# Kernel optimization log

Hardware: AMD Instinct MI355X
Metric: run time of the kernel (lower is better)

Reference implementation:

```python
"""Hybrid decoder trunk: DEPTH layers of [pre-RMSNorm -> parallel head groups (RetNet retention | NSA sparse attention | chunked gMLP spatial gating) -> one output projection -> residual] then [pre-RMSNorm -> SwiGLU FFN -> residual].

Inputs: x (BATCH, SEQ, D_MODEL) float32 plus per-layer parameters stacked on a leading DEPTH axis and one T5 relative-bias table (N_BUCKETS, N_NSA) shared by all layers.
Output: (BATCH, SEQ, D_MODEL).
All mixers are causal: position t reads positions <= t only.
"""
import math
import jax, jax.numpy as jnp
from jax import lax
import numpy as np

D_MODEL = 1024
BATCH = 2
SEQ = 8192
DEPTH = 2

HEAD_DIM = 64
N_RET = 6
N_NSA = 6
N_KV = 2
HPG = N_NSA // N_KV
N_GM = 4
GM_DIM = 64
RET_W = N_RET * HEAD_DIM
NSA_W = N_NSA * HEAD_DIM
GM_W = N_GM * GM_DIM
MIX_W = RET_W + NSA_W + GM_W
RET_CHUNK = 128
CMP_LEN = 32
CMP_STRIDE = 16
SEL_BLOCK = 64
N_SEL = 16
WINDOW = 512
Q_BLOCK = 128
GM_CHUNK = 128
N_BUCKETS = 32
MAX_DISTANCE = 128
ROPE_THETA = 10000.0
D_FF = -(-8 * D_MODEL // (3 * 256)) * 256
SPLIT_SIZES = (RET_W, RET_W, RET_W, RET_W, NSA_W, 3 * 2 * N_KV * HEAD_DIM, 3 * N_NSA, 2 * GM_W)
IN_W = sum(SPLIT_SIZES)
EPS = 1e-6
BIG = 1e9
NEG = -1e30


def rms_norm(x, gain=None):
    xf = x.astype(jnp.float32)
    y = xf * lax.rsqrt(jnp.mean(xf * xf, axis=-1, keepdims=True) + EPS)
    if gain is not None:
        y = y * gain.astype(jnp.float32)
    return y.astype(x.dtype)


def rope(x, pos):
    half = x.shape[-1] // 2
    inv = ROPE_THETA ** (-jnp.arange(half, dtype=jnp.float32) / half)
    ang = pos.astype(jnp.float32)[:, None] * inv[None, :]
    cos = jnp.cos(ang)[None, :, None, :]
    sin = jnp.sin(ang)[None, :, None, :]
    x1 = x[..., :half].astype(jnp.float32)
    x2 = x[..., half:].astype(jnp.float32)
    return jnp.concatenate([x1 * cos - x2 * sin, x2 * cos + x1 * sin], axis=-1).astype(x.dtype)


def t5_bucket(dist):
    n = jnp.maximum(dist, 0)
    max_exact = N_BUCKETS // 2
    nf = jnp.maximum(n, 1).astype(jnp.float32)
    large = max_exact + (jnp.log(nf / max_exact) / math.log(MAX_DISTANCE / max_exact)
                         * (N_BUCKETS - max_exact)).astype(jnp.int32)
    large = jnp.minimum(large, N_BUCKETS - 1)
    return jnp.where(n < max_exact, n, large)


def masked_softmax(logits, mask):
    s = jnp.where(mask, logits.astype(jnp.float32), NEG)
    return jax.nn.softmax(s, axis=-1) * mask


def retention(q, k, v, g):
    """RetNet multi-scale retention, chunkwise-recurrent form. q,k,v,g: (B,T,H,d) -> (B,T,H*d)."""
    B, T, H, d = q.shape
    C = RET_CHUNK
    nc = T // C
    f32 = jnp.float32
    to_chunks = lambda a: a.astype(f32).reshape(B, nc, C, H, d).transpose(0, 3, 1, 2, 4)
    qc, kc, vc = to_chunks(q), to_chunks(k * d ** -0.5), to_chunks(v)
    log_gamma = jnp.log(1.0 - 2.0 ** (-5.0 - jnp.arange(H, dtype=f32)))
    idx = jnp.arange(C, dtype=f32)
    diff = idx[:, None] - idx[None, :]
    decay = jnp.where(diff >= 0, jnp.exp(jnp.maximum(diff, 0.0)[None] * log_gamma[:, None, None]), 0.0)
    scores = jnp.einsum('bhcnd,bhcmd->bhcnm', qc, kc) * decay[:, None]
    inner = jnp.einsum('bhcnm,bhcme->bhcne', scores, vc)
    zeta = jnp.exp((C - 1 - idx)[None, :] * log_gamma[:, None])
    xi = jnp.exp((idx + 1)[None, :] * log_gamma[:, None])
    chunk_decay = jnp.exp(C * log_gamma)

    def step(R, kv):
        kt, vt = kv
        R_new = chunk_decay[None, :, None, None] * R + jnp.einsum('bhmd,bhme->bhde', kt * zeta[None, :, :, None], vt)
        return R_new, R

    R0 = jnp.zeros((B, H, d, d), f32)
    _, R_prev = lax.scan(step, R0, (kc.transpose(2, 0, 1, 3, 4), vc.transpose(2, 0, 1, 3, 4)))
    cross = jnp.einsum('bhcnd,cbhde->bhcne', qc, R_prev) * xi[None, :, None, :, None]
    o = (inner + cross).transpose(0, 2, 3, 1, 4).reshape(B, T, H, d)
    o = rms_norm(o) * jax.nn.silu(g.astype(f32))
    return o.reshape(B, T, H * d).astype(q.dtype)


def nsa(q, kv, gates, q_gain, k_gain, cmp_pe, cmp_w1, cmp_w2, rel_bias):
    """Native sparse attention. q (B,T,N_NSA,d); kv (B,T,3,2,N_KV,d) [branch, k/v]; gates (B,T,N_NSA,3)."""
    B, T, _, d = q.shape
    out_dtype = q.dtype
    q = rms_norm(q, q_gain) * d ** -0.5
    q = q.reshape(B, T, N_KV, HPG, d).transpose(0, 2, 3, 1, 4)
    kv = kv.transpose(2, 3, 0, 4, 1, 5)

    n_cmp = (T - CMP_LEN) // CMP_STRIDE + 1
    blk_idx = np.arange(n_cmp)[:, None] * CMP_STRIDE + np.arange(CMP_LEN)[None, :]

    def compress(a, j):
        blocks = a[:, :, blk_idx] + cmp_pe[j]
        flat = blocks.reshape(B, N_KV, n_cmp, CMP_LEN * d)
        return jax.nn.gelu(flat @ cmp_w1[j]) @ cmp_w2[j]

    k_cmp = rms_norm(compress(kv[0, 0], 0), k_gain[0])
    v_cmp = compress(kv[0, 1], 1)
    cmp_end = jnp.asarray(blk_idx[:, -1], jnp.int32)

    n_slc = T // SEL_BLOCK
    n_sel = min(N_SEL, n_slc)
    k_sel = rms_norm(kv[1, 0], k_gain[1]).reshape(B, N_KV, n_slc, SEL_BLOCK, d)
    v_sel = kv[1, 1].reshape(B, N_KV, n_slc, SEL_BLOCK, d)
    cs = np.arange(n_cmp)[:, None] * CMP_STRIDE
    ss = np.arange(n_slc)[None, :] * SEL_BLOCK
    overlap = np.clip(np.minimum(cs + CMP_LEN, ss + SEL_BLOCK) - np.maximum(cs, ss), 0, None) // CMP_STRIDE
    overlap = jnp.asarray(overlap, jnp.float32)

    pad = ((0, 0), (0, 0), (WINDOW, 0), (0, 0))
    k_win = jnp.pad(rms_norm(kv[2, 0], k_gain[2]), pad)
    v_win = jnp.pad(kv[2, 1], pad)

    gates_t = jax.nn.sigmoid(gates.astype(jnp.float32)).reshape(B, T, N_KV, HPG, 3).transpose(0, 2, 3, 1, 4)
    bias_tab = rel_bias.reshape(N_BUCKETS, N_KV, HPG)
    bi = jnp.arange(B)[:, None, None, None]
    gi = jnp.arange(N_KV)[None, :, None, None]
    K_SEL = n_sel * SEL_BLOCK

    def block(i):
        q0 = i * Q_BLOCK
        qb = lax.dynamic_slice_in_dim(q, q0, Q_BLOCK, axis=3)
        t = q0 + jnp.arange(Q_BLOCK, dtype=jnp.int32)

        dist_c = t[:, None] - cmp_end[None, :]
        bias_c = bias_tab[t5_bucket(dist_c)].transpose(2, 3, 0, 1)
        s_c = jnp.einsum('bghqd,bgnd->bghqn', qb, k_cmp) + bias_c
        p_c = masked_softmax(s_c, dist_c >= 0)
        o_c = jnp.einsum('bghqn,bgnd->bghqd', p_c, v_cmp)

        imp = jnp.einsum('bghqn,nj->bgqj', p_c, overlap)
        cur = (t // SEL_BLOCK)[:, None]
        j = jnp.arange(n_slc)[None, :]
        imp = jnp.where((j == 0) | (j == cur) | (j == cur - 1), BIG, imp)
        imp = jnp.where(j > cur, -BIG, imp)
        _, sel = lax.top_k(imp, n_sel)
        ks = k_sel[bi, gi, sel].reshape(B, N_KV, Q_BLOCK, K_SEL, d)
        vs = v_sel[bi, gi, sel].reshape(B, N_KV, Q_BLOCK, K_SEL, d)
        pos = sel[..., None] * SEL_BLOCK + jnp.arange(SEL_BLOCK, dtype=jnp.int32)
        dist_s = (t[None, None, :, None, None] - pos).reshape(B, N_KV, Q_BLOCK, K_SEL)
        bias_s = bias_tab[t5_bucket(dist_s), gi].transpose(0, 1, 4, 2, 3)
        s_s = jnp.einsum('bghqd,bgqkd->bghqk', qb, ks) + bias_s
        p_s = masked_softmax(s_s, (dist_s >= 0)[:, :, None])
        o_s = jnp.einsum('bghqk,bgqkd->bghqd', p_s, vs)

        kw = lax.dynamic_slice_in_dim(k_win, q0, WINDOW + Q_BLOCK, axis=2)
        vw = lax.dynamic_slice_in_dim(v_win, q0, WINDOW + Q_BLOCK, axis=2)
        s_pos = q0 - WINDOW + jnp.arange(WINDOW + Q_BLOCK, dtype=jnp.int32)
        dist_w = t[:, None] - s_pos[None, :]
        mask_w = (dist_w >= 0) & (dist_w < WINDOW) & (s_pos[None, :] >= 0)
        bias_w = bias_tab[t5_bucket(dist_w)].transpose(2, 3, 0, 1)
        s_w = jnp.einsum('bghqd,bgkd->bghqk', qb, kw) + bias_w
        p_w = masked_softmax(s_w, mask_w)
        o_w = jnp.einsum('bghqk,bgkd->bghqd', p_w, vw)

        g = lax.dynamic_slice_in_dim(gates_t, q0, Q_BLOCK, axis=3)
        return g[..., 0:1] * o_c + g[..., 1:2] * o_s + g[..., 2:3] * o_w

    out = lax.map(block, jnp.arange(T // Q_BLOCK, dtype=jnp.int32))
    return out.transpose(1, 0, 4, 2, 3, 5).reshape(B, T, N_NSA * d).astype(out_dtype)


def spatial_gating(z, ws, b):
    """Chunked causal gMLP spatial gating. z (B,T,2*GM_W) -> (B,T,GM_W)."""
    B, T, _ = z.shape
    nch = T // GM_CHUNK
    z = jax.nn.gelu(z)
    u, v = jnp.split(z, 2, axis=-1)
    v = rms_norm(v.reshape(B, nch, GM_CHUNK, N_GM, GM_DIM))
    causal = jnp.tril(jnp.ones((GM_CHUNK, GM_CHUNK), ws.dtype))
    sv = jnp.einsum('gts,bcsgd->bctgd', ws * causal, v) + b.T[None, None, :, :, None]
    return (u.reshape(B, nch, GM_CHUNK, N_GM, GM_DIM) * sv).reshape(B, T, GM_W)


def setup_inputs(seed: int = 0) -> dict:
    key = jax.random.key(seed)
    ks = jax.random.split(key, 16)
    f32 = jnp.float32
    nrm = lambda k, shape, scale: jax.random.normal(k, shape, f32) * scale
    return {
        "x": nrm(ks[0], (BATCH, SEQ, D_MODEL), 1.0),
        "attn_norm": 1.0 + nrm(ks[1], (DEPTH, D_MODEL), 0.02),
        "w_in": nrm(ks[2], (DEPTH, D_MODEL, IN_W), D_MODEL ** -0.5),
        "w_out": nrm(ks[3], (DEPTH, MIX_W, D_MODEL), MIX_W ** -0.5),
        "nsa_q_gain": 1.0 + nrm(ks[4], (DEPTH, HEAD_DIM), 0.02),
        "nsa_k_gain": 1.0 + nrm(ks[5], (DEPTH, 3, HEAD_DIM), 0.02),
        "cmp_pe": nrm(ks[6], (DEPTH, 2, CMP_LEN, HEAD_DIM), 0.1),
        "cmp_w1": nrm(ks[7], (DEPTH, 2, CMP_LEN * HEAD_DIM, HEAD_DIM), (CMP_LEN * HEAD_DIM) ** -0.5),
        "cmp_w2": nrm(ks[8], (DEPTH, 2, HEAD_DIM, HEAD_DIM), HEAD_DIM ** -0.5),
        "gm_ws": nrm(ks[9], (DEPTH, N_GM, GM_CHUNK, GM_CHUNK), GM_CHUNK ** -0.5),
        "gm_b": 1.0 + nrm(ks[10], (DEPTH, N_GM, GM_CHUNK), 0.02),
        "ffn_norm": 1.0 + nrm(ks[11], (DEPTH, D_MODEL), 0.02),
        "w_gate_up": nrm(ks[12], (DEPTH, D_MODEL, 2 * D_FF), D_MODEL ** -0.5),
        "w_down": nrm(ks[13], (DEPTH, D_FF, D_MODEL), D_FF ** -0.5),
        "rel_bias": nrm(ks[14], (N_BUCKETS, N_NSA), 0.5),
    }


def reference(x, attn_norm, w_in, w_out, nsa_q_gain, nsa_k_gain, cmp_pe, cmp_w1, cmp_w2,
              gm_ws, gm_b, ffn_norm, w_gate_up, w_down, rel_bias):
    B, T, _ = x.shape
    pos = jnp.arange(T, dtype=jnp.int32)
    split_points = [int(s) for s in np.cumsum(SPLIT_SIZES)[:-1]]
    for l in range(DEPTH):
        h = rms_norm(x, attn_norm[l])
        proj = h @ w_in[l]
        r_q, r_k, r_v, r_g, n_q, n_kv, n_g, gm_z = jnp.split(proj, split_points, axis=-1)
        hs = (B, T, N_RET, HEAD_DIM)
        ret_o = retention(rope(r_q.reshape(hs), pos), rope(r_k.reshape(hs), pos),
                          r_v.reshape(hs), r_g.reshape(hs))
        nsa_o = nsa(n_q.reshape(B, T, N_NSA, HEAD_DIM),
                    n_kv.reshape(B, T, 3, 2, N_KV, HEAD_DIM),
                    n_g.reshape(B, T, N_NSA, 3),
                    nsa_q_gain[l], nsa_k_gain[l], cmp_pe[l], cmp_w1[l], cmp_w2[l], rel_bias)
        gm_o = spatial_gating(gm_z, gm_ws[l], gm_b[l])
        mix = jnp.concatenate([ret_o, nsa_o.astype(ret_o.dtype), gm_o.astype(ret_o.dtype)], axis=-1)
        x = x + (mix @ w_out[l]).astype(x.dtype)
        h = rms_norm(x, ffn_norm[l])
        gate, up = jnp.split(h @ w_gate_up[l], 2, axis=-1)
        x = x + ((jax.nn.silu(gate) * up) @ w_down[l]).astype(x.dtype)
    return x
```

## Files before the change

### kernel.hip

```cpp
#include <hip/hip_runtime.h>
#include <hip/hip_cooperative_groups.h>
#include <stdint.h>
#include <stdio.h>
namespace cg = cooperative_groups;
namespace pg8 {
#define PG8_LAS __attribute__((address_space(3)))
typedef unsigned short bf16_t;
typedef short bf16x8 __attribute__((ext_vector_type(8)));
typedef float f32x4 __attribute__((ext_vector_type(4)));
typedef unsigned u32x4 __attribute__((ext_vector_type(4)));
constexpr int BM = 256, BK = 64, HALF = 128, HTB = HALF * BK * 2  , STAGE_BYTES = 8 * HTB, NXCD = 8, WGM = 8;

__host__ __device__ __forceinline__ int lds_byte(int r, int c) { const int st = (r >> 4) * 2 + (c >> 5), rr = r & 15, cc = c & 31, ob = rr * 64 + cc * 2; return st * 1024 + (ob ^ (((ob >> 9) & 1) << 5)); }
__host__ __device__ __forceinline__ void stage_rc(int b, int& R, int& C) { const int st = b / 1024, sb = b % 1024, swz = sb ^ (((sb >> 9) & 1) << 5); R = (st >> 1) * 16 + swz / 64; C = (st & 1) * 32 + (swz % 64) / 2; }
__host__ __device__ __forceinline__ int perm32(int rho) { const int n = rho >> 4, i = rho & 15; return 8 * (i >> 2) + 4 * n + (i & 3); }

struct Unit { int pm, pn; };
struct Gemm { const bf16_t* A; const bf16_t* Bt; int M, N, K; };

struct StaticOrder {
    int nM, nN, nwg, G, c;
    __host__ __device__ void init(int M, int N, int G_, int c_) { nM = M / BM; nN = N / BM; nwg = nM * nN; G = G_; c = c_; }
    __host__ __device__ bool next(int i, Unit& u) const {
        const long L = (long)i * G + c; if (L >= nwg) return false;
        int wgid = (int)L; { const int q = nwg / NXCD, r = nwg % NXCD, xcd = wgid % NXCD, off = wgid / NXCD; wgid = (xcd < r ? xcd * (q + 1) : r * (q + 1) + (xcd - r) * q) + off; }
        const int nig = WGM * nN, gid = wgid / nig, fm = gid * WGM, gsz = (nM - fm) < WGM ? (nM - fm) : WGM;
        u.pm = fm + ((wgid % nig) % gsz); u.pn = (wgid % nig) / gsz; return true;
    }
    __device__ __forceinline__ void a_ready(const Unit&) const {}
    __device__ __forceinline__ void done(const Unit&) const {}
};

struct OneUnit {
    int pm, pn; bool have;
    __host__ __device__ bool next(int i, Unit& u) const { if (i > 0 || !have) return false; u.pm = pm; u.pn = pn; return true; }
    __device__ __forceinline__ void a_ready(const Unit&) const {}
    __device__ __forceinline__ void done(const Unit&) const {}
};
__device__ __forceinline__ unsigned cvt_pk_bf16(float lo, float hi) { unsigned r; asm volatile("v_cvt_pk_bf16_f32 %0, %1, %2" : "=v"(r) : "v"(lo), "v"(hi)); return r; }
typedef float f32x2 __attribute__((ext_vector_type(2)));
template <class Epi, class Sched, bool ALIGN_EPI = false, bool SP2 = false>
__device__ __forceinline__ void gemm_phase(PG8_LAS unsigned char* lds, const Gemm g, const Sched& S, const Epi& E, const int tid) {
    const int wid = __builtin_amdgcn_readfirstlane(tid >> 6), lane = tid & 63, wr = wid >> 2, wc = wid & 3, fr = lane & 15, fq = lane >> 4;
    const int K = g.K, nt = K / BK;
    unsigned voffA[2], voffB[2];
#pragma unroll
    for (int i = 0; i < 2; ++i) { int R, C; stage_rc(tid * 16 + i * 8192, R, C); const int Rb = Epi::PERM ? ((R & ~31) + perm32(R & 31)) : R;
        voffA[i] = (unsigned)(R * K + C) * 2u; voffB[i] = (unsigned)(Rb * K + C) * 2u; }
    const size_t kstep = (size_t)(BK * 2);
    const size_t hstep = (size_t)HALF * K * 2;
    const size_t tstep = 2 * hstep;
    const unsigned ldsw = (unsigned)wid * 1024u;
    const int aoff = lds_byte(wr * 64 + fr, fq * 8), boff = lds_byte(wc * 32 + fr, fq * 8);
#define PG8_SA(b, h) (((b) * 2 + (h)) * HTB)
#define PG8_SB(b, h) ((4 + (b) * 2 + (h)) * HTB)
#define PG8_STAGE(bufoff, gbase, voff) do { _Pragma("unroll") for (int _i = 0; _i < 2; ++_i) \
        __builtin_amdgcn_global_load_lds((const unsigned*)((const char*)(gbase) + (voff)[_i]), (PG8_LAS unsigned*)(lds + (bufoff) + ldsw + _i * 8192), 16, 0, 0); } while (0)
#define PG8_LDA(dst, b, h) do { _Pragma("unroll") for (int m = 0; m < 4; ++m) _Pragma("unroll") for (int k = 0; k < 2; ++k) dst[m][k] = *(const PG8_LAS bf16x8*)(lds + PG8_SA(b, h) + aoff + m * 2048 + k * 1024); } while (0)
#define PG8_LDB(dst, b, h) do { _Pragma("unroll") for (int n = 0; n < 2; ++n) _Pragma("unroll") for (int k = 0; k < 2; ++k) dst[n][k] = *(const PG8_LAS bf16x8*)(lds + PG8_SB(b, h) + boff + n * 2048 + k * 1024); } while (0)
#define PG8_MMA(ai, bj, At, Bt) do { __builtin_amdgcn_s_setprio(1); _Pragma("unroll") for (int m = 0; m < 4; ++m) _Pragma("unroll") for (int n = 0; n < 2; ++n) _Pragma("unroll") for (int k = 0; k < 2; ++k) \
        acc[ai][bj][m][n] = __builtin_amdgcn_mfma_f32_16x16x32_bf16(Bt[n][k], At[m][k], acc[ai][bj][m][n], 0, 0, 0); __builtin_amdgcn_s_setprio(0); } while (0)
#define PG8_WAIT_V(n) asm volatile("s_waitcnt vmcnt(" #n ")" ::: "memory")
#define PG8_WAIT_L(n) asm volatile("s_waitcnt lgkmcnt(" #n ")" ::: "memory")
#define PG8_BAR __builtin_amdgcn_s_barrier()
#define PG8_SCHED __builtin_amdgcn_sched_barrier(0)
    Unit cur, nxt; int ui = 0;
    if (!S.next(0, cur)) return;
    f32x4 acc[2][2][4][2];
#pragma unroll
    for (int a = 0; a < 2; ++a)
#pragma unroll
        for (int b = 0; b < 2; ++b)
#pragma unroll
            for (int m = 0; m < 4; ++m)
#pragma unroll
                for (int n = 0; n < 2; ++n) acc[a][b][m][n] = (f32x4){0.f, 0.f, 0.f, 0.f};
    bf16x8 At[4][2], B0[2][2], B1[2][2];
    const char* cA = (const char*)g.A + (size_t)cur.pm * tstep; const char* cB = (const char*)g.Bt + (size_t)cur.pn * tstep;
    S.a_ready(cur);
    if constexpr (SP2) {
        PG8_STAGE(PG8_SB(0, 0), cB, voffB); PG8_STAGE(PG8_SB(0, 1), cB + hstep, voffB); PG8_STAGE(PG8_SA(0, 0), cA, voffA); PG8_STAGE(PG8_SA(0, 1), cA + hstep, voffA);
        if (wr == 1) PG8_BAR;
        PG8_WAIT_V(2); PG8_BAR;
        PG8_STAGE(PG8_SB(1, 0), cB + kstep, voffB); PG8_STAGE(PG8_SA(1, 0), cA + kstep, voffA); PG8_STAGE(PG8_SB(1, 1), cB + hstep + kstep, voffB);
        PG8_WAIT_V(6); PG8_BAR;
    } else {
        PG8_STAGE(PG8_SB(0, 0), cB, voffB); PG8_STAGE(PG8_SA(0, 0), cA, voffA); PG8_STAGE(PG8_SB(0, 1), cB + hstep, voffB); PG8_STAGE(PG8_SA(0, 1), cA + hstep, voffA);
        if (wr == 1) PG8_BAR;
        PG8_WAIT_V(4); PG8_BAR;
        PG8_STAGE(PG8_SB(1, 0), cB + kstep, voffB); PG8_STAGE(PG8_SA(1, 0), cA + kstep, voffA); PG8_STAGE(PG8_SB(1, 1), cB + hstep + kstep, voffB);
        PG8_WAIT_V(6); PG8_BAR;
    }
    for (;;) {
        const bool has_next = S.next(ui + 1, nxt);
        const char* nA = has_next ? (const char*)g.A + (size_t)nxt.pm * tstep : cA; const char* nB = has_next ? (const char*)g.Bt + (size_t)nxt.pn * tstep : cB;
        for (int t = 0; t < nt; t += 2) {
            const bool last = (t == nt - 2);
            const char* a1 = cA + (size_t)(t + 1) * kstep;
            const char* a2 = last ? nA : cA + (size_t)(t + 2) * kstep; const char* b2 = last ? nB : cB + (size_t)(t + 2) * kstep;
            const char* a3 = a2 + kstep; const char* b3 = b2 + kstep;
            if (last && has_next) S.a_ready(nxt);
            if constexpr (SP2) {
            PG8_LDB(B0, 0, 0); PG8_LDB(B1, 0, 1); PG8_SCHED; PG8_LDA(At, 0, 0); PG8_STAGE(PG8_SA(1, 1), a1 + hstep, voffA);
            PG8_WAIT_V(8); PG8_WAIT_L(0); PG8_BAR; PG8_MMA(0, 0, At, B0); PG8_MMA(0, 1, At, B1); PG8_BAR; PG8_SCHED;
            PG8_LDA(At, 0, 1); PG8_STAGE(PG8_SB(0, 0), b2, voffB); PG8_STAGE(PG8_SB(0, 1), b2 + hstep, voffB); PG8_STAGE(PG8_SA(0, 0), a2, voffA);
            PG8_WAIT_V(8); PG8_WAIT_L(0); PG8_BAR; PG8_MMA(1, 0, At, B0); PG8_MMA(1, 1, At, B1); PG8_BAR; PG8_SCHED;
            PG8_LDB(B0, 1, 0); PG8_LDB(B1, 1, 1); PG8_SCHED; PG8_LDA(At, 1, 0); PG8_STAGE(PG8_SA(0, 1), a2 + hstep, voffA);
            PG8_WAIT_V(8); PG8_WAIT_L(0); PG8_BAR; PG8_MMA(0, 0, At, B0); PG8_MMA(0, 1, At, B1); PG8_BAR; PG8_SCHED;
            PG8_LDA(At, 1, 1); PG8_STAGE(PG8_SB(1, 0), b3, voffB); PG8_STAGE(PG8_SB(1, 1), b3 + hstep, voffB); PG8_STAGE(PG8_SA(1, 0), a3, voffA);
            PG8_WAIT_V(8); PG8_WAIT_L(0); PG8_BAR; PG8_MMA(1, 0, At, B0); PG8_MMA(1, 1, At, B1); PG8_BAR; PG8_SCHED;
            } else {
            PG8_LDB(B0, 0, 0); PG8_SCHED; PG8_LDA(At, 0, 0); PG8_STAGE(PG8_SA(1, 1), a1 + hstep, voffA);
            PG8_WAIT_L(8); PG8_BAR; PG8_WAIT_L(0); PG8_MMA(0, 0, At, B0); PG8_BAR; PG8_SCHED;
            PG8_LDB(B1, 0, 1); PG8_STAGE(PG8_SB(0, 0), b2, voffB);
            PG8_BAR; PG8_WAIT_L(0); PG8_MMA(0, 1, At, B1); PG8_BAR;
            PG8_LDA(At, 0, 1); PG8_STAGE(PG8_SA(0, 0), a2, voffA);
            PG8_BAR; PG8_WAIT_L(0); PG8_MMA(1, 0, At, B0); PG8_BAR; PG8_SCHED;
            PG8_STAGE(PG8_SB(0, 1), b2 + hstep, voffB);
            PG8_WAIT_V(6); PG8_BAR; PG8_MMA(1, 1, At, B1); PG8_BAR;
            PG8_LDB(B0, 1, 0); PG8_SCHED; PG8_LDA(At, 1, 0); PG8_STAGE(PG8_SA(0, 1), a2 + hstep, voffA);
            PG8_WAIT_L(8); PG8_BAR; PG8_WAIT_L(0); PG8_MMA(0, 0, At, B0); PG8_BAR; PG8_SCHED;
            PG8_LDB(B1, 1, 1); PG8_STAGE(PG8_SB(1, 0), b3, voffB);
            PG8_BAR; PG8_WAIT_L(0); PG8_MMA(0, 1, At, B1); PG8_BAR;
            PG8_LDA(At, 1, 1); PG8_STAGE(PG8_SA(1, 0), a3, voffA);
            PG8_BAR; PG8_WAIT_L(0); PG8_MMA(1, 0, At, B0); PG8_BAR; PG8_SCHED;
            PG8_STAGE(PG8_SB(1, 1), b3 + hstep, voffB);
            PG8_WAIT_V(6); PG8_BAR; PG8_MMA(1, 1, At, B1); PG8_BAR;
            }
        }
        if constexpr (ALIGN_EPI) { if (wr == 0) PG8_BAR; }
        if constexpr (!Epi::AFTER_DRAIN) { E(acc, cur, wr, wc, fr, fq); S.done(cur); }
        if (!has_next) break;
#pragma unroll
        for (int a = 0; a < 2; ++a)
#pragma unroll
            for (int b = 0; b < 2; ++b)
#pragma unroll
                for (int m = 0; m < 4; ++m)
#pragma unroll
                    for (int n = 0; n < 2; ++n) acc[a][b][m][n] = (f32x4){0.f, 0.f, 0.f, 0.f};
        cur = nxt; cA = nA; cB = nB; ++ui;
        if constexpr (ALIGN_EPI) { if (wr == 1) PG8_BAR; }
    }
    PG8_WAIT_V(0);
    if constexpr (!ALIGN_EPI) { if (wr == 0) PG8_BAR; }
    PG8_BAR;
    if constexpr (Epi::AFTER_DRAIN) { E.fused(acc, cur, wr, wc, fr, fq, lds, wid, lane); S.done(cur); }
#undef PG8_SA
#undef PG8_SB
#undef PG8_STAGE
#undef PG8_LDA
#undef PG8_LDB
#undef PG8_MMA
#undef PG8_WAIT_V
#undef PG8_WAIT_L
#undef PG8_BAR
#undef PG8_SCHED
}
}

#ifndef PG8_SP2
#define PG8_SP2 true
#endif
#ifndef PG8_ALIGN
#define PG8_ALIGN true
#endif

typedef unsigned short bf16_t;
typedef float f32x4 __attribute__((ext_vector_type(4)));
typedef unsigned u32x4 __attribute__((ext_vector_type(4)));
#define LAS __attribute__((address_space(3)))

#define T_ 8192
#define M_ 16384
#define D_ 1024
#define INW 3218
#define NPROJ 3328
#define DFF 2816
#define EPS 1e-6f
#define NTHR 512

struct Cx { int tid, bid, G, wv; };
__device__ __forceinline__ int lane_id() { int l; asm volatile("v_mbcnt_lo_u32_b32 %0, -1, 0\n\tv_mbcnt_hi_u32_b32 %0, -1, %0" : "=v"(l)); return l; }
__device__ __forceinline__ void hand_publish(unsigned* cnt) { asm volatile("s_waitcnt vmcnt(0)" ::: "memory"); __hip_atomic_fetch_add(cnt, 1u, __ATOMIC_RELAXED, __HIP_MEMORY_SCOPE_AGENT); }
__device__ __forceinline__ void hand_wait(unsigned* cnt, unsigned need) { unsigned sp = 0; while (__hip_atomic_load(cnt, __ATOMIC_RELAXED, __HIP_MEMORY_SCOPE_AGENT) < need) { __builtin_amdgcn_s_sleep(4); if (++sp > (1u << 22)) break; }
  asm volatile("" ::: "memory"); }
struct P {
  const float *x, *attn_norm, *w_in, *w_out, *q_gain, *k_gain, *cmp_pe, *cmp_w1, *cmp_w2, *gm_ws, *gm_b, *ffn_norm, *w_gu, *w_down, *rel_bias;
  float* out; unsigned char* ws;
};

constexpr size_t MiB = 1u << 20;
constexpr size_t OFF_HB = 0;
constexpr size_t OFF_ACT = 0;
constexpr size_t OFF_MIX = 100 * MiB;
constexpr size_t OFF_GATES = 132 * MiB;
constexpr size_t OFF_KC = 134 * MiB;
constexpr size_t OFF_VC = 134 * MiB + 512 * 1024;
constexpr size_t OFF_RS = 135 * MiB;
constexpr size_t OFF_ROPE = 148 * MiB;
constexpr size_t OFF_WIN = 152 * MiB;
constexpr size_t OFF_WO = 165 * MiB;
constexpr size_t OFF_WGU = 169 * MiB;
constexpr size_t OFF_WD = 191 * MiB;
constexpr size_t OFF_XB = 204 * MiB;
constexpr size_t OFF_SSQ = 236 * MiB;
constexpr size_t OFF_SELQ = 237 * MiB;
constexpr size_t OFF_CTR = 238 * MiB;
constexpr size_t OFF_BAR = 238 * MiB + 65536;
constexpr size_t OFF_RT = 239 * MiB;
constexpr size_t OFF_W1T = 245 * MiB;
constexpr size_t OFF_C1 = 246 * MiB;
constexpr size_t OFF_WSB = 246 * MiB + 65536;
constexpr size_t OFF_W2F = 247 * MiB + 65536;
constexpr size_t OFF_BTAB = 247 * MiB;

constexpr int LDS_BYTES = 147456;

__device__ __forceinline__ float bf2f(bf16_t v) { return __uint_as_float(((unsigned)v) << 16); }
__device__ __forceinline__ bf16_t f2bf(float f) { unsigned u = __float_as_uint(f); u += 0x7fffu + ((u >> 16) & 1u); return (bf16_t)(u >> 16); }
__device__ __forceinline__ unsigned pk2(float lo, float hi) { unsigned r; asm("v_cvt_pk_bf16_f32 %0, %1, %2" : "=v"(r) : "v"(lo), "v"(hi)); return r; }
__device__ __forceinline__ float gelu_tanh(float x) { const float y = -2.3022082f * (x + 0.044715f * x * x * x); return x * __builtin_amdgcn_rcpf(1.f + __builtin_amdgcn_exp2f(y)); }
__device__ __forceinline__ void div2(float n0, float d0, float n1, float d1, float& q0, float& q1) { const float r = __builtin_amdgcn_rcpf(d0 * d1); q0 = n0 * d1 * r; q1 = n1 * d0 * r; }
__device__ __forceinline__ void gelu2(float& a, float& b) {
  const float ea = fminf(__builtin_amdgcn_exp2f(-2.3022082f * (a + 0.044715f * a * a * a)), 1e15f), eb = fminf(__builtin_amdgcn_exp2f(-2.3022082f * (b + 0.044715f * b * b * b)), 1e15f);
  div2(a, 1.f + ea, b, 1.f + eb, a, b); }
__device__ __forceinline__ float sigmoidf(float x) { return __builtin_amdgcn_rcpf(1.f + __builtin_amdgcn_exp2f(-1.4426950408889634f * x)); }
#define rsqrtf(x) __builtin_amdgcn_rsqf(x)
__device__ __forceinline__ float wave_sum(float v) {
#pragma unroll
  for (int o = 1; o < 64; o <<= 1) v += __shfl_xor(v, o);
  return v;
}
__device__ __forceinline__ float wave_max(float v) {
#pragma unroll
  for (int o = 1; o < 64; o <<= 1) v = fmaxf(v, __shfl_xor(v, o));
  return v;
}
__device__ __forceinline__ int t5_bucket(int n) {
  if (n < 16) return n;
  int b = 16;
  b += (n >= 19); b += (n >= 21); b += (n >= 24); b += (n >= 27); b += (n >= 31); b += (n >= 35); b += (n >= 40); b += (n >= 46);
  b += (n >= 52); b += (n >= 59); b += (n >= 67); b += (n >= 77); b += (n >= 87); b += (n >= 99); b += (n >= 113);
  return b;
}
#define WSYNC() do { __builtin_amdgcn_fence(__ATOMIC_RELEASE, "wavefront"); __builtin_amdgcn_wave_barrier(); __builtin_amdgcn_fence(__ATOMIC_ACQUIRE, "wavefront"); } while (0)

__device__ __forceinline__ int proj_col0(int g) { return (g < 42) ? 64 * g : 2706 + 64 * (g - 42); }
__device__ __forceinline__ float row_rstd(const float* ssq, int row, int fq) {
  const f32x4 s = *(const f32x4*)(ssq + (size_t)row * 16 + 4 * fq);
  float t = (s[0] + s[1]) + (s[2] + s[3]);
  t += __shfl_xor(t, 16); t += __shfl_xor(t, 32);
  return rsqrtf(t * (1.f / D_) + EPS);
}
struct EpiProj {
  static constexpr bool PERM = true, AFTER_DRAIN = false;
  const float* ssq; bf16_t* HB; float* gates; const float2* rope; const float* q_gain; const float* k_gain;
  template <int TYPE>
  __device__ __forceinline__ void rows(const f32x4 (&acc)[2][2][4][2], const pg8::Unit& u, int wr, int fr, int fq, int gidx, float sc, float dec_l2, const float* gn_) const {
    const float* __restrict__ ssq = this->ssq; const float2* __restrict__ rope = this->rope; const float* __restrict__ gn = gn_;
    bf16_t* __restrict__ HB = this->HB; float* __restrict__ gates = this->gates;
    float gv[2][8];
    if (TYPE == 2) {
#pragma unroll
      for (int bj = 0; bj < 2; ++bj)
#pragma unroll
        for (int i = 0; i < 8; ++i) gv[bj][i] = gn[32 * bj + 8 * fq + i] * sc;
    }
#pragma unroll
    for (int ai = 0; ai < 2; ++ai)
#pragma unroll
      for (int m = 0; m < 4; ++m) {
        const int row = u.pm * 256 + ai * 128 + wr * 64 + m * 16 + fr;
        const float rstd = row_rstd(ssq, row, fq);
        float v[2][8];
#pragma unroll
        for (int bj = 0; bj < 2; ++bj)
#pragma unroll
          for (int n = 0; n < 2; ++n)
#pragma unroll
            for (int e = 0; e < 4; ++e) v[bj][4 * n + e] = acc[ai][bj][m][n][e] * rstd;
        if (TYPE == 0) {
          const float2* tb = rope + (size_t)(row & (T_ - 1)) * 32 + 8 * fq;
          const float scr = sc * __builtin_amdgcn_exp2f((float)(row & 127) * dec_l2);
#pragma unroll
          for (int i = 0; i < 8; ++i) { const float2 cs = tb[i]; const float x1 = v[0][i], x2 = v[1][i]; v[0][i] = (x1 * cs.x - x2 * cs.y) * scr; v[1][i] = (x2 * cs.x + x1 * cs.y) * scr; }
        }
        if (TYPE == 3 || TYPE == 4) {
#pragma unroll
          for (int bj = 0; bj < 2; ++bj)
#pragma unroll
            for (int i = 0; i < 8; i += 2) gelu2(v[bj][i], v[bj][i + 1]);
        }
        if (TYPE == 2 || TYPE == 4) {
          float ss = 0.f;
#pragma unroll
          for (int bj = 0; bj < 2; ++bj)
#pragma unroll
            for (int i = 0; i < 8; ++i) ss += v[bj][i] * v[bj][i];
          ss += __shfl_xor(ss, 16); ss += __shfl_xor(ss, 32);
          const float rs = rsqrtf(ss * (1.f / 64.f) + EPS);
#pragma unroll
          for (int bj = 0; bj < 2; ++bj)
#pragma unroll
            for (int i = 0; i < 8; ++i) v[bj][i] = (TYPE == 2) ? v[bj][i] * rs * gv[bj][i] : v[bj][i] * rs;
        }
        if (TYPE == 5) {
          float* gp = gates + (size_t)row * 24 + 8 * fq;
#pragma unroll
          for (int i = 0; i < 8; ++i) if (8 * fq + i < 18) gp[i] = sigmoidf(v[0][i]);
        } else {
          bf16_t* dst = HB + ((size_t)gidx * M_ + row) * 64 + 8 * fq;
#pragma unroll
          for (int bj = 0; bj < 2; ++bj) { u32x4 w; w.x = pk2(v[bj][0], v[bj][1]); w.y = pk2(v[bj][2], v[bj][3]); w.z = pk2(v[bj][4], v[bj][5]); w.w = pk2(v[bj][6], v[bj][7]); *(u32x4*)(dst + 32 * bj) = w; }
        }
      }
  }
  __device__ __forceinline__ void operator()(const f32x4 (&acc)[2][2][4][2], const pg8::Unit& u, int wr, int wc, int fr_in, int fq_in) const {
    int fr = fr_in, fq = fq_in; asm volatile("" : "+v"(fr), "+v"(fq));
    const int gidx = u.pn * 4 + wc;
    if (gidx > 50) return;
    if (gidx < 12) { const float lg2 = log2f(1.f - exp2f(-5.f - (float)(gidx % 6))); rows<0>(acc, u, wr, fr, fq, gidx, (gidx >= 6) ? 0.125f : 1.f, (gidx >= 6) ? -lg2 : lg2, nullptr); }
    else if (gidx < 24) rows<1>(acc, u, wr, fr, fq, gidx, 1.f, 0.f, nullptr);
    else if (gidx < 30) rows<2>(acc, u, wr, fr, fq, gidx, 0.125f * 1.4426950408889634f, 0.f, q_gain);
    else if (gidx == 34 || gidx == 35) rows<2>(acc, u, wr, fr, fq, gidx, 1.f, 0.f, k_gain + 64);
    else if (gidx == 38 || gidx == 39) rows<2>(acc, u, wr, fr, fq, gidx, 1.f, 0.f, k_gain + 128);
    else if (gidx < 42) rows<1>(acc, u, wr, fr, fq, gidx, 1.f, 0.f, nullptr);
    else if (gidx < 46) rows<3>(acc, u, wr, fr, fq, gidx, 1.f, 0.f, nullptr);
    else if (gidx < 50) rows<4>(acc, u, wr, fr, fq, gidx, 1.f, 0.f, nullptr);
    else rows<5>(acc, u, wr, fr, fq, gidx, 1.f, 0.f, nullptr);
  }
};
struct EpiRes {
  static constexpr bool PERM = true, AFTER_DRAIN = false;
  const float* xin32; float* xout32; bf16_t* xb; float* ssq;
  template <bool IN32, bool OUT32>
  __device__ __forceinline__ void rows(const f32x4 (&acc)[2][2][4][2], const pg8::Unit& u, int wr, int wc, int fr, int fq) const {
#pragma unroll
    for (int ai = 0; ai < 2; ++ai)
#pragma unroll
      for (int m = 0; m < 4; ++m) {
        const int row = u.pm * 256 + ai * 128 + wr * 64 + m * 16 + fr;
        float ss = 0.f;
#pragma unroll
        for (int bj = 0; bj < 2; ++bj) {
          const size_t o = (size_t)row * D_ + u.pn * 256 + bj * 128 + wc * 32 + 8 * fq;
          f32x4 x0, x1;
          if (IN32) { x0 = *(const f32x4*)(xin32 + o); x1 = *(const f32x4*)(xin32 + o + 4); }
          else { const u32x4 w = *(const u32x4*)(xb + o); x0 = (f32x4){__uint_as_float(w.x << 16), __uint_as_float(w.x & 0xffff0000u), __uint_as_float(w.y << 16), __uint_as_float(w.y & 0xffff0000u)};
                 x1 = (f32x4){__uint_as_float(w.z << 16), __uint_as_float(w.z & 0xffff0000u), __uint_as_float(w.w << 16), __uint_as_float(w.w & 0xffff0000u)}; }
          const f32x4 y0 = x0 + acc[ai][bj][m][0], y1 = x1 + acc[ai][bj][m][1];
          if (OUT32) { *(f32x4*)(xout32 + o) = y0; *(f32x4*)(xout32 + o + 4) = y1; }
          else { u32x4 w; w.x = pk2(y0[0], y0[1]); w.y = pk2(y0[2], y0[3]); w.z = pk2(y1[0], y1[1]); w.w = pk2(y1[2], y1[3]); *(u32x4*)(xb + o) = w;
            ss += (y0[0] * y0[0] + y0[1] * y0[1]) + (y0[2] * y0[2] + y0[3] * y0[3]) + (y1[0] * y1[0] + y1[1] * y1[1]) + (y1[2] * y1[2] + y1[3] * y1[3]); }
        }
        if (!OUT32) { ss += __shfl_xor(ss, 16); ss += __shfl_xor(ss, 32);
          if (fq == 0) ssq[(size_t)row * 16 + u.pn * 4 + wc] = ss; }
      }
  }
  __device__ __forceinline__ void operator()(const f32x4 (&acc)[2][2][4][2], const pg8::Unit& u, int wr, int wc, int fr_in, int fq_in) const {
    int fr = fr_in, fq = fq_in; asm volatile("" : "+v"(fr), "+v"(fq));
    if (xin32) rows<true, false>(acc, u, wr, wc, fr, fq); else if (xout32) rows<false, true>(acc, u, wr, wc, fr, fq); else rows<false, false>(acc, u, wr, wc, fr, fq);
  }
};
struct EpiGU {
  static constexpr bool PERM = true, AFTER_DRAIN = false;
  const float* ssq; bf16_t* act;
  __device__ __forceinline__ void operator()(const f32x4 (&acc)[2][2][4][2], const pg8::Unit& u, int wr, int wc, int fr_in, int fq_in) const {
    int fr = fr_in, fq = fq_in; asm volatile("" : "+v"(fr), "+v"(fq));
    const float* __restrict__ ssq = this->ssq; bf16_t* __restrict__ act = this->act;
#pragma unroll
    for (int ai = 0; ai < 2; ++ai)
#pragma unroll
      for (int m = 0; m < 4; ++m) {
        const int row = u.pm * 256 + ai * 128 + wr * 64 + m * 16 + fr;
        const float rstd = row_rstd(ssq, row, fq);
        float a[8];
#pragma unroll
        for (int n = 0; n < 2; ++n)
#pragma unroll
          for (int e = 0; e < 4; e += 2) { const float g0 = acc[ai][0][m][n][e] * rstd, u0 = acc[ai][1][m][n][e] * rstd, g1 = acc[ai][0][m][n][e + 1] * rstd, u1 = acc[ai][1][m][n][e + 1] * rstd;
            const float e0 = fminf(__builtin_amdgcn_exp2f(-1.4426950408889634f * g0), 1e15f), e1 = fminf(__builtin_amdgcn_exp2f(-1.4426950408889634f * g1), 1e15f);
            div2(g0 * u0, 1.f + e0, g1 * u1, 1.f + e1, a[4 * n + e], a[4 * n + e + 1]); }
        u32x4 w; w.x = pk2(a[0], a[1]); w.y = pk2(a[2], a[3]); w.z = pk2(a[4], a[5]); w.w = pk2(a[6], a[7]);
        *(u32x4*)(act + (size_t)row * DFF + u.pn * 128 + wc * 32 + 8 * fq) = w;
      }
  }
};

__device__ __forceinline__ void transpose_item(const float* W, int K, int ldw, const float* gain, bf16_t* WT, int v0, int src0, int nvalid, int k0, LAS float* scr, int lane) {
  const int col = lane & 31;
  float wv[32];
#pragma unroll
  for (int i = 0; i < 32; ++i) { const int kk = 2 * i + (lane >> 5); wv[i] = (col < nvalid) ? W[(size_t)(k0 + kk) * ldw + src0 + col] : 0.f; }
#pragma unroll
  for (int i = 0; i < 32; ++i) { const int kk = 2 * i + (lane >> 5); scr[kk * 33 + col] = gain ? wv[i] * gain[k0 + kk] : wv[i]; }
  asm volatile("s_waitcnt lgkmcnt(0)" ::: "memory");
  const int c = lane & 7;
#pragma unroll
  for (int j = 0; j < 4; ++j) { const int n = (lane >> 3) + 8 * j; const LAS float* s = scr + (8 * c) * 33 + n;
    u32x4 o; o.x = pk2(s[0 * 33], s[1 * 33]); o.y = pk2(s[2 * 33], s[3 * 33]); o.z = pk2(s[4 * 33], s[5 * 33]); o.w = pk2(s[6 * 33], s[7 * 33]);
    *(u32x4*)(WT + (size_t)(v0 + n) * K + k0 + 8 * c) = o; }
  asm volatile("s_waitcnt lgkmcnt(0)" ::: "memory");
}
__device__ __forceinline__ void convert_weights(const P& p, LAS unsigned char* lds, int wave, int lane, int gw, int NGW, int it0, int it1) {
  LAS float* scr = (LAS float*)(lds + wave * 16384);
  for (int it = it0 + gw; it < it1; it += NGW) {
    const int layer = it / 6400; int r = it % 6400;
    if (r < 1664) {
      const int vb = r >> 4, kb = r & 15, v0 = vb * 32, pn = v0 >> 8, bj = (v0 >> 7) & 1, wc = (v0 >> 5) & 3, g = pn * 4 + wc;
      int src0 = 0, nvalid = 32;
      if (g < 50) src0 = proj_col0(g) + 32 * bj; else if (g == 50 && bj == 0) { src0 = 2688; nvalid = 18; } else nvalid = 0;
      transpose_item(p.w_in + (size_t)layer * D_ * INW, D_, INW, p.attn_norm + layer * D_, (bf16_t*)(p.ws + OFF_WIN) + (size_t)layer * NPROJ * D_, v0, src0, nvalid, kb * 64, scr, lane);
      continue;
    }
    r -= 1664;
    if (r < 512) { const int vb = r >> 4, kb = r & 15;
      transpose_item(p.w_out + (size_t)layer * D_ * D_, D_, D_, nullptr, (bf16_t*)(p.ws + OFF_WO) + (size_t)layer * D_ * D_, vb * 32, vb * 32, 32, kb * 64, scr, lane); continue; }
    r -= 512;
    if (r < 2816) { const int vb = r >> 4, kb = r & 15, v0 = vb * 32, pn = v0 >> 8, bj = (v0 >> 7) & 1, c0 = v0 & 127;
      transpose_item(p.w_gu + (size_t)layer * D_ * 2 * DFF, D_, 2 * DFF, p.ffn_norm + layer * D_, (bf16_t*)(p.ws + OFF_WGU) + (size_t)layer * 2 * DFF * D_, v0, bj * DFF + 128 * pn + c0, 32, kb * 64, scr, lane); continue; }
    r -= 2816;
    { const int vb = r / 44, kb = r % 44;
      transpose_item(p.w_down + (size_t)layer * DFF * D_, DFF, D_, nullptr, (bf16_t*)(p.ws + OFF_WD) + (size_t)layer * D_ * DFF, vb * 32, vb * 32, 32, kb * 64, scr, lane); }
  }
}
__device__ __forceinline__ void ph_prologue(const Cx& cx, const P& p, LAS unsigned char* lds) {
  const int tid = cx.tid, lane = tid & 63, wave = tid >> 6;
  LAS float* scr = (LAS float*)(lds + wave * 16384);
  const int gw = cx.bid * 8 + wave, NGW = cx.G * 8;
  convert_weights(p, lds, wave, lane, gw, NGW, 0, 1664);
  bf16_t* XB = (bf16_t*)(p.ws + OFF_XB); float* ssq = (float*)(p.ws + OFF_SSQ);
  for (int r = gw; r < M_; r += 2 * NGW) {
    const int r2 = r + NGW;
    const f32x4* xa = (const f32x4*)(p.x + (size_t)r * D_); const f32x4* xb2 = (const f32x4*)(p.x + (size_t)((r2 < M_) ? r2 : r) * D_);
    f32x4 va[4], vb[4];
#pragma unroll
    for (int j = 0; j < 4; ++j) { va[j] = xa[lane + 64 * j]; vb[j] = xb2[lane + 64 * j]; }
    float sa = 0.f, sb = 0.f;
#pragma unroll
    for (int j = 0; j < 4; ++j) { sa += (va[j][0] * va[j][0] + va[j][1] * va[j][1]) + (va[j][2] * va[j][2] + va[j][3] * va[j][3]); sb += (vb[j][0] * vb[j][0] + vb[j][1] * vb[j][1]) + (vb[j][2] * vb[j][2] + vb[j][3] * vb[j][3]);
      *(uint2*)(XB + (size_t)r * D_ + (lane + 64 * j) * 4) = make_uint2(pk2(va[j][0], va[j][1]), pk2(va[j][2], va[j][3]));
      if (r2 < M_) *(uint2*)(XB + (size_t)r2 * D_ + (lane + 64 * j) * 4) = make_uint2(pk2(vb[j][0], vb[j][1]), pk2(vb[j][2], vb[j][3])); }
    sa = wave_sum(sa); sb = wave_sum(sb);
    if (lane < 16) { ssq[(size_t)r * 16 + lane] = (lane == 0) ? sa : 0.f; if (r2 < M_) ssq[(size_t)r2 * 16 + lane] = (lane == 0) ? sb : 0.f; }
  }
  if (cx.bid == 0) for (int i = tid; i < 1024; i += NTHR) ((unsigned*)(p.ws + OFF_CTR))[i] = 0u;
  for (int it = gw; it < 256; it += NGW) { const int mj = it >> 6, vb = (it >> 5) & 1, kb = it & 31;
    transpose_item(p.cmp_w1 + (size_t)mj * 2048 * 64, 2048, 64, nullptr, (bf16_t*)(p.ws + OFF_W1T) + (size_t)mj * 64 * 2048, vb * 32, vb * 32, 32, kb * 64, scr, lane); }
  for (int it = gw; it < 256; it += NGW) { const int mj = it >> 6, f = it & 63; const float* w1 = p.cmp_w1 + (size_t)mj * 2048 * 64 + f; const float* pe = p.cmp_pe + (size_t)mj * 2048;
    float a = 0.f; for (int i = lane; i < 2048; i += 64) a += pe[i] * w1[(size_t)i * 64];
    a = wave_sum(a); if (lane == 0) ((float*)(p.ws + OFF_C1))[it] = a; }
  for (int i = cx.bid * NTHR + tid; i < 6 * 768; i += cx.G * NTHR) { const int hd = i / 768, k = i % 768; float v = 0.f;
    if (k < 115) v = (k == 0) ? -1e30f : p.rel_bias[t5_bucket(k - 1) * 6 + hd] * 1.4426950408889634f;
    else if (k >= 128 && k < 642) { const int kk = k - 128; v = (kk == 0 || kk == 513) ? -1e30f : p.rel_bias[t5_bucket(kk - 1) * 6 + hd] * 1.4426950408889634f; }
    ((float*)(p.ws + OFF_BTAB))[i] = v; }
  for (int i = cx.bid * NTHR + tid; i < 4 * 4096; i += cx.G * NTHR) {
    const int mj = i >> 12, jj = i & 7, ln = (i >> 3) & 63, s2 = (i >> 9) & 1, fb = (i >> 10) & 1, eb = (i >> 11) & 1, r32_ = ln & 31, hi_ = ln >> 5;
    ((bf16_t*)(p.ws + OFF_W2F))[i] = f2bf(p.cmp_w2[(size_t)mj * 4096 + (32 * fb + 16 * s2 + 8 * (jj >> 2) + 4 * hi_ + (jj & 3)) * 64 + 32 * eb + r32_]); }
  for (int i = cx.bid * NTHR + tid; i < 2 * 4 * 128 * 128; i += cx.G * NTHR) { const int tt = (i >> 7) & 127, ss = i & 127; ((bf16_t*)(p.ws + OFF_WSB))[i] = (ss <= tt) ? f2bf(p.gm_ws[i]) : (bf16_t)0; }
  float2* tab = (float2*)(p.ws + OFF_ROPE);
  for (int i = cx.bid * NTHR + tid; i < T_ * 32; i += cx.G * NTHR) {
    const int t = i >> 5, k = i & 31;
    const float inv = powf(10000.0f, -(float)k / 32.0f);
    const float ang = (float)t * inv;
    tab[i] = make_float2(cosf(ang), sinf(ang));
  }
}
namespace att {
using bf16x8 = __attribute__((ext_vector_type(8))) short;
using s16x4 = __attribute__((ext_vector_type(4))) short;
using f32x16 = __attribute__((ext_vector_type(16))) float;
constexpr int NW = 8, QBLK = 32, QB = 256, KVBLK = 64;
constexpr int SLOTB = 8192, LDS_K = 0, LDS_V = 3 * SLOTB, LDS_WS = 6 * SLOTB, LDS_OST = LDS_WS + NW * 256, LDS_TAB = LDS_OST + NW * 8192, LDS_SELW = LDS_TAB + 2304, LDS_END = LDS_SELW + NW * 512;
static_assert(LDS_END <= 131072, "attention LDS");
constexpr float NEGBIG = -1e30f;
#define SBAR() __builtin_amdgcn_sched_barrier(0)
#define PIN(x) asm volatile("" : "+v"(x))
#define MFMA(a, b, c) __builtin_amdgcn_mfma_f32_32x32x16_bf16(a, b, c, 0, 0, 0)
#define WAIT_BAR(N) asm volatile("s_waitcnt vmcnt(" #N ") lgkmcnt(0)\n\ts_barrier" ::: "memory")
__device__ __forceinline__ int crow(int r, int hi) { return (r & 3) + 8 * (r >> 2) + 4 * hi; }
__device__ __forceinline__ unsigned cvtpk(float lo, float hi) { unsigned r; asm("v_cvt_pk_bf16_f32 %0, %1, %2" : "=v"(r) : "v"(lo), "v"(hi)); return r; }
__device__ __forceinline__ void glds16(const void* g, unsigned lds_base) {
  unsigned sv; asm volatile("s_mov_b32 %0, m0\n\ts_mov_b32 m0, %2\n\ts_nop 0\n\tglobal_load_lds_dwordx4 %1, off\n\ts_mov_b32 m0, %0" : "=&s"(sv) : "v"(g), "s"(lds_base) : "memory"); }
typedef __attribute__((address_space(3))) const char* lds_cptr;
typedef short v4i16_t __attribute__((ext_vector_type(4)));
__device__ __forceinline__ void kload2(bf16x8* kf, lds_cptr kp, int d0) { kf[2 * d0] = *(const __attribute__((address_space(3))) bf16x8*)(kp + d0 * 2048); kf[2 * d0 + 1] = *(const __attribute__((address_space(3))) bf16x8*)(kp + d0 * 2048 + 512); }
__device__ __forceinline__ s16x4 vtr(lds_cptr p) { return __builtin_bit_cast(s16x4, __builtin_amdgcn_ds_read_tr16_b64_v4i16((__attribute__((address_space(3))) v4i16_t*)p)); }
#define MX3(a, b, c) __builtin_fmaxf(__builtin_fmaxf((a), (b)), (c))
__device__ __forceinline__ float rowmax(const f32x16& p0, const f32x16& p1) {
  float a = MX3(p0[0], p0[1], p1[0]), b = MX3(p0[2], p0[3], p1[1]); a = MX3(a, p1[2], p1[3]);
#pragma unroll
  for (int r = 4; r < 16; r += 4) { a = MX3(a, p0[r], p0[r + 1]); b = MX3(b, p0[r + 2], p0[r + 3]); a = MX3(a, p1[r], p1[r + 1]); b = MX3(b, p1[r + 2], p1[r + 3]); }
  float m = __builtin_fmaxf(a, b); auto rr = __builtin_amdgcn_permlane32_swap(__float_as_uint(m), __float_as_uint(m), false, false);
  return __builtin_fmaxf(__uint_as_float(rr[0]), __uint_as_float(rr[1])); }
template <int S, int IMAX>
__device__ __forceinline__ void bias_hook(f32x16& p0, f32x16& p1, int dl, const __attribute__((address_space(3))) float* tab) {
#pragma unroll
  for (int r = 0; r < 16; ++r) { const int c = (r & 3) + 8 * (r >> 2); const int d0 = dl - S * c, d1 = d0 - 32 * S;
    p0[r] += tab[1 + min(max(d0, -1), IMAX)]; p1[r] += tab[1 + min(max(d1, -1), IMAX)]; } }

template <int MODE>
__device__ __forceinline__ void nsa_pass(const int tid, const bf16_t* Qrows, const bf16_t* __restrict__ Kt0, const bf16_t* __restrict__ Vt0, const int NT, const int dq, const float b31,
                                         const float* gate, char* lds, const bool first, const bool preK = false, const bf16_t* __restrict__ nextK = nullptr) {
  constexpr int S = (MODE == 2) ? 16 : 1, IMAX = (MODE == 1) ? 512 : 113; constexpr float REF = 8.f;
  const int lane = tid & 63, r32 = lane & 31, hi = lane >> 5; const int wid = __builtin_amdgcn_readfirstlane(tid >> 6);
  const bf16_t* Qw = Qrows + (size_t)(wid * QBLK) * 64;
  const unsigned lds0 = (unsigned)(uintptr_t)lds; float* wsf = (float*)(lds + LDS_WS) + wid * 64;
  const __attribute__((address_space(3))) float* tab = (const __attribute__((address_space(3))) float*)(uintptr_t)(lds0 + LDS_TAB);
  const __attribute__((address_space(3))) unsigned* selw = (const __attribute__((address_space(3))) unsigned*)(uintptr_t)(lds0 + LDS_SELW + wid * 512);
  const bf16_t* ksrc = Kt0 + (size_t)lane * 64 + wid * 8;
  const bf16_t* vsrc = Vt0 + (size_t)(16 * (wid & 3) + (lane >> 2)) * 64 + (wid >> 2) * 32 + (lane & 3) * 8;
  const unsigned kdst = lds0 + LDS_K + wid * 1024, vdst = lds0 + LDS_V + wid * 1024;
#define DMA_K(t, slot) glds16(ksrc + (size_t)(t) * KVBLK * 64, (unsigned)__builtin_amdgcn_readfirstlane(kdst + (slot)))
#define DMA_V(t, slot) glds16(vsrc + (size_t)(t) * KVBLK * 64, (unsigned)__builtin_amdgcn_readfirstlane(vdst + (slot)))
  const lds_cptr vp0 = (lds_cptr)(uintptr_t)lds0 + LDS_V + ((lane >> 4) & 1) * 32 + (lane & 3) * 8 + (4 * hi + ((lane & 15) >> 2)) * 64;
  const lds_cptr kp0 = (lds_cptr)(uintptr_t)lds0 + LDS_K + hi * 1024 + r32 * 16;
  if (!preK) { DMA_K(0, 0); DMA_V(0, 0); DMA_K(1, SLOTB); } else { DMA_V(0, 0); }
  bf16x8 qr[4];
#pragma unroll
  for (int d0 = 0; d0 < 4; ++d0) qr[d0] = *reinterpret_cast<const bf16x8*>(&Qw[(size_t)r32 * 64 + d0 * 16 + hi * 8]);
  float l_reg = 0.f; f32x16 o[2]; o[0] = f32x16{}; o[1] = f32x16{};
  f32x16 zero16 = f32x16{}; PIN(zero16);
  const int qrel = wid * QBLK + r32;
  const int dlq = dq + qrel - S * 4 * hi;
  f32x16 pA0, pA1, pB0, pB1; bf16x8 kf[8]; s16x4 vlo[8], vhi[8]; u32x4 pw0, pw1, pw2, pw3;
  int sl_prev = 0, sl_cur = 0, sl_next = SLOTB;
#define ROT() do { sl_prev = sl_cur; sl_cur = sl_next; sl_next = (sl_next == 2 * SLOTB) ? 0 : sl_next + SLOTB; } while (0)
#define EX(v) __builtin_amdgcn_exp2f((v) + nmh)
#define SELBIT(t) ((MODE == 0) ? (((selw[(t)] >> r32) & 1u) != 0u) : true)
  if (!preK) { DMA_K(2, 2 * SLOTB); WAIT_BAR(3); } else { WAIT_BAR(1); }
  _Pragma("unroll") for (int d0 = 0; d0 < 4; ++d0) kload2(kf, kp0, d0);
  pA0 = MFMA(kf[0], qr[0], zero16); pA1 = MFMA(kf[1], qr[0], zero16); pA0 = MFMA(kf[2], qr[1], pA0); pA1 = MFMA(kf[3], qr[1], pA1);
  pA0 = MFMA(kf[4], qr[2], pA0); pA1 = MFMA(kf[5], qr[2], pA1); pA0 = MFMA(kf[6], qr[3], pA0); pA1 = MFMA(kf[7], qr[3], pA1);
  { const bool band0 = (MODE != 0) || (NT < 8);
    if (band0) bias_hook<S, IMAX>(pA0, pA1, dlq, tab);
    const float bc = band0 ? 0.f : b31; const bool sb = SELBIT(0);
    const float nmh = sb ? bc - REF : NEGBIG;
#pragma unroll
    for (int r = 0; r < 16; ++r) { pA0[r] = EX(pA0[r]); pA1[r] = EX(pA1[r]); } }
  WAIT_BAR(0);
  DMA_K(3, 0); DMA_V(1, SLOTB); ROT();
  _Pragma("unroll") for (int d0 = 0; d0 < 4; ++d0) kload2(kf, kp0 + sl_cur, d0);
  WAIT_BAR(2);
#define PKW(P, i) cvtpk(P[i], P[i + 1])
#define PAF(k) __builtin_bit_cast(bf16x8, pw##k)
#define VFR(i) (bf16x8){vlo[i][0], vlo[i][1], vlo[i][2], vlo[i][3], vhi[i][0], vhi[i][1], vhi[i][2], vhi[i][3]}
#define VRD(i) do { vlo[i] = vtr(vp_ + (((i) >> 2) * 4096 + ((i) & 3) * 1024)); vhi[i] = vtr(vp_ + (((i) >> 2) * 4096 + ((i) & 3) * 1024 + 512)); } while (0)
#define KRD(G, d0) do { if (G) { kload2(kf, kp0 + sl_next, d0); SBAR(); } } while (0)
#define GAPA(MF, a0, a1, a2, a3, W0, W1, PW) do { MF; sacc += a0; sacc += a1; sacc += a2; sacc += a3; W0; W1; PIN(PW); PIN(sacc); SBAR(); } while (0)
#define GAPB(MF, X, i) do { MF; X[i] = EX(X[i]); X[i + 1] = EX(X[i + 1]); X[i + 2] = EX(X[i + 2]); X[i + 3] = EX(X[i + 3]); PIN(X); SBAR(); } while (0)
#define STEP(C0, C1, P0, P1, t, MASK, GK, GV, GL) do { SBAR(); \
    const lds_cptr vp_ = vp0 + sl_prev; \
    VRD(0); SBAR(); float sacc = P0[0] + P0[1]; \
                    GAPA(C0 = MFMA(kf[0], qr[0], zero16), P0[2], P0[3], P0[4], P0[5],     pw0[0] = PKW(P0, 0),  pw0[1] = PKW(P0, 2),  pw0); \
    VRD(4); SBAR(); GAPA(C1 = MFMA(kf[1], qr[0], zero16), P0[6], P0[7], P0[8], P0[9],     pw0[2] = PKW(P0, 4),  pw0[3] = PKW(P0, 6),  pw0); \
    VRD(1); SBAR(); GAPA(C0 = MFMA(kf[2], qr[1], C0),    P0[10], P0[11], P0[12], P0[13], pw1[0] = PKW(P0, 8),  pw1[1] = PKW(P0, 10), pw1); \
    VRD(5); SBAR(); GAPA(C1 = MFMA(kf[3], qr[1], C1),    P0[14], P0[15], P1[0], P1[1],   pw1[2] = PKW(P0, 12), pw1[3] = PKW(P0, 14), pw1); \
    VRD(2); SBAR(); GAPA(C0 = MFMA(kf[4], qr[2], C0),    P1[2], P1[3], P1[4], P1[5],     pw2[0] = PKW(P1, 0),  pw2[1] = PKW(P1, 2),  pw2); \
    VRD(6); SBAR(); GAPA(C1 = MFMA(kf[5], qr[2], C1),    P1[6], P1[7], P1[8], P1[9],     pw2[2] = PKW(P1, 4),  pw2[3] = PKW(P1, 6),  pw2); \
    VRD(3); SBAR(); GAPA(C0 = MFMA(kf[6], qr[3], C0),    P1[10], P1[11], P1[12], P1[13], pw3[0] = PKW(P1, 8),  pw3[1] = PKW(P1, 10), pw3); \
    VRD(7); SBAR(); GAPA(C1 = MFMA(kf[7], qr[3], C1),    P1[14], P1[15], 0.f, 0.f,       pw3[2] = PKW(P1, 12), pw3[3] = PKW(P1, 14), pw3); \
    l_reg += sacc; \
    if (GK) DMA_K((t) + 3, sl_cur); if (GV) DMA_V((t) + 1, sl_next); \
    if (MASK) bias_hook<S, IMAX>(C0, C1, dlq - S * 64 * (t), tab); \
    const float bc_ = (MASK) ? 0.f : b31; const bool sb_ = SELBIT(t); \
    const float nmh = sb_ ? bc_ - REF : NEGBIG; SBAR(); \
    GAPB(o[0] = MFMA(PAF(0), VFR(0), o[0]), C0, 0);              GAPB(o[1] = MFMA(PAF(0), VFR(4), o[1]), C0, 4); \
    KRD(GL, 0); GAPB(o[0] = MFMA(PAF(1), VFR(1), o[0]), C0, 8);  KRD(GL, 1); GAPB(o[1] = MFMA(PAF(1), VFR(5), o[1]), C0, 12); \
    KRD(GL, 2); GAPB(o[0] = MFMA(PAF(2), VFR(2), o[0]), C1, 0);  KRD(GL, 3); GAPB(o[1] = MFMA(PAF(2), VFR(6), o[1]), C1, 4); \
    GAPB(o[0] = MFMA(PAF(3), VFR(3), o[0]), C1, 8);              GAPB(o[1] = MFMA(PAF(3), VFR(7), o[1]), C1, 12); \
    } while (0)
  int t = 1;
  if (MODE == 0) {
    for (; t + 7 < NT; t += 2) {
      STEP(pB0, pB1, pA0, pA1, t, false, true, true, true);     WAIT_BAR(2); ROT();
      STEP(pA0, pA1, pB0, pB1, t + 1, false, true, true, true); WAIT_BAR(2); ROT();
    }
  }
#define ENDW(tt) do { if ((tt) + 3 < NT) { WAIT_BAR(2); } else if ((tt) + 2 < NT) { WAIT_BAR(1); } else { WAIT_BAR(0); } } while (0)
  for (; t + 1 < NT; t += 2) {
    STEP(pB0, pB1, pA0, pA1, t, true, (t + 3 < NT), (t + 1 < NT), (t + 1 < NT));         ENDW(t);     ROT();
    STEP(pA0, pA1, pB0, pB1, t + 1, true, (t + 4 < NT), (t + 2 < NT), (t + 2 < NT));     ENDW(t + 1); ROT();
  }
  if (nextK) { const bf16_t* nk = nextK + (size_t)lane * 64 + wid * 8;
    glds16(nk, (unsigned)__builtin_amdgcn_readfirstlane(kdst)); glds16(nk + 4096, (unsigned)__builtin_amdgcn_readfirstlane(kdst + SLOTB)); glds16(nk + 8192, (unsigned)__builtin_amdgcn_readfirstlane(kdst + 2 * SLOTB)); }
  STEP(pB0, pB1, pA0, pA1, NT - 1, true, false, false, false);
  { float sacc = pB0[0] + pB0[1];
#pragma unroll
    for (int r = 2; r < 16; ++r) sacc += pB0[r];
#pragma unroll
    for (int r = 0; r < 16; ++r) sacc += pB1[r];
    l_reg += sacc;
    pw0 = (u32x4){PKW(pB0, 0), PKW(pB0, 2), PKW(pB0, 4), PKW(pB0, 6)}; pw1 = (u32x4){PKW(pB0, 8), PKW(pB0, 10), PKW(pB0, 12), PKW(pB0, 14)};
    pw2 = (u32x4){PKW(pB1, 0), PKW(pB1, 2), PKW(pB1, 4), PKW(pB1, 6)}; pw3 = (u32x4){PKW(pB1, 8), PKW(pB1, 10), PKW(pB1, 12), PKW(pB1, 14)};
    const lds_cptr vp_ = vp0 + sl_cur; _Pragma("unroll") for (int i = 0; i < 8; ++i) VRD(i);
    o[0] = MFMA(PAF(0), VFR(0), o[0]); o[1] = MFMA(PAF(0), VFR(4), o[1]); o[0] = MFMA(PAF(1), VFR(1), o[0]); o[1] = MFMA(PAF(1), VFR(5), o[1]);
    o[0] = MFMA(PAF(2), VFR(2), o[0]); o[1] = MFMA(PAF(2), VFR(6), o[1]); o[0] = MFMA(PAF(3), VFR(3), o[0]); o[1] = MFMA(PAF(3), VFR(7), o[1]); }
  { auto rr = __builtin_amdgcn_permlane32_swap(__float_as_uint(l_reg), __float_as_uint(l_reg), false, false); l_reg = __uint_as_float(rr[0]) + __uint_as_float(rr[1]); }
  if (hi == 0) wsf[32 + r32] = (l_reg > 0.f) ? gate[(size_t)qrel * 24] / l_reg : 0.f;
  asm volatile("s_waitcnt lgkmcnt(0)" ::: "memory");
  float rli[16];
#pragma unroll
  for (int r = 0; r < 16; ++r) rli[r] = wsf[32 + crow(r, hi)];
  float* stg = (float*)(lds + LDS_OST) + wid * 2048;
  if (first) {
#pragma unroll
    for (int r = 0; r < 16; ++r) { const int orow = crow(r, hi);
#pragma unroll
      for (int d0 = 0; d0 < 2; ++d0) stg[orow * 64 + d0 * 32 + r32] = o[d0][r] * rli[r]; }
  } else {
#pragma unroll
    for (int r = 0; r < 16; ++r) { const int orow = crow(r, hi);
#pragma unroll
      for (int d0 = 0; d0 < 2; ++d0) stg[orow * 64 + d0 * 32 + r32] += o[d0][r] * rli[r]; }
  }
  asm volatile("s_waitcnt lgkmcnt(0)\n\ts_barrier" ::: "memory");
#undef DMA_K
#undef DMA_V
#undef ROT
#undef EX
#undef SELBIT
#undef PKW
#undef PAF
#undef VFR
#undef VRD
#undef KRD
#undef ENDW
#undef GAPA
#undef GAPB
#undef STEP
}
#undef SBAR
#undef PIN
#undef MFMA
#undef WAIT_BAR
#undef MX3
}

#define L2E 1.4426950408889634f
__device__ __forceinline__ void topk_unit(const Cx& cx, const P& p, int layer, int u, char* lds) {
  using att::bf16x8; using att::f32x16;
  const int tid = cx.tid, lane = tid & 63, r32 = lane & 31, hi = lane >> 5, wid = cx.wv, grp = wid & 3, half = wid >> 2;
  const int qb = 63 - (u >> 2), bg = u & 3, b = bg >> 1, g = bg & 1, q0 = qb * 128;
  const int ntile64 = ((((q0 + 127) >> 4) + 1) + 63) >> 6;
  if (tid == 0) hand_wait((unsigned*)(p.ws + OFF_CTR) + 512 + layer * 64 + bg * 16, 16u);
  __syncthreads();
  const bf16_t* KCb = (const bf16_t*)(p.ws + OFF_KC) + (size_t)bg * 512 * 64;
  const unsigned lds0 = (unsigned)(uintptr_t)lds;
  constexpr int L_IMP = 65536, L_LSUM = 131072 + 1024, L_TAB = 139264;
  for (int i = tid; i < ntile64 * 512; i += NTHR) { const int n = i >> 3, c = i & 7; const unsigned long long* q8 = (const unsigned long long*)(KCb + (size_t)n * 64 + c * 8);
    const unsigned long long a = __hip_atomic_load(q8, __ATOMIC_RELAXED, __HIP_MEMORY_SCOPE_AGENT), b2 = __hip_atomic_load(q8 + 1, __ATOMIC_RELAXED, __HIP_MEMORY_SCOPE_AGENT);
    *(u32x4*)(lds + (n >> 6) * 8192 + c * 1024 + (n & 63) * 16) = (u32x4){(unsigned)a, (unsigned)(a >> 32), (unsigned)b2, (unsigned)(b2 >> 32)}; }
  float* tabw = (float*)(lds + L_TAB);
  for (int i = tid; i < 3 * 115; i += NTHR) { const int h = i / 115, k = i % 115; tabw[i] = ((const float*)(p.ws + OFF_BTAB))[(g * 3 + h) * 768 + k]; }
  float* impw = (float*)(lds + L_IMP) + wid * 2048;
#pragma unroll
  for (int s2 = 0; s2 < 32; ++s2) impw[s2 * 64 + lane] = 0.f;
  __syncthreads();
  const __attribute__((address_space(3))) float* tab = (const __attribute__((address_space(3))) float*)(uintptr_t)(lds0 + L_TAB);
  const att::lds_cptr kp0 = (att::lds_cptr)(uintptr_t)lds0 + hi * 1024 + r32 * 16;
  const int tq0 = q0 + grp * 32, t = tq0 + r32, cur = tq0 >> 6;
  const int NT32 = ((tq0 >> 4) + 1 + 31) >> 5;
  const int Th = (NT32 + 1) >> 1, T0 = half ? Th : 0, T1 = half ? NT32 : Th;
  const int nfar = (tq0 - 144) >> 4;
  const int Tnear0 = (nfar >= 31) ? ((nfar - 31) >> 5) + 1 : 0;
  const bf16_t* HB = (const bf16_t*)(p.ws + OFF_HB);
  float b31[3];
#pragma unroll
  for (int h = 0; h < 3; ++h) b31[h] = p.rel_bias[31 * 6 + g * 3 + h] * L2E;
  const int dl0 = t - 31 - 64 * hi;
  f32x16 zero16 = f32x16{}; asm volatile("" : "+v"(zero16));
#define TK_SCORES(T, h, sv) do { const att::lds_cptr kp_ = kp0 + ((T) >> 1) * 8192 + ((T) & 1) * 512; \
    const bf16x8 k0_ = *(const __attribute__((address_space(3))) bf16x8*)(kp_), k1_ = *(const __attribute__((address_space(3))) bf16x8*)(kp_ + 2048), \
                 k2_ = *(const __attribute__((address_space(3))) bf16x8*)(kp_ + 4096), k3_ = *(const __attribute__((address_space(3))) bf16x8*)(kp_ + 6144); \
    sv = __builtin_amdgcn_mfma_f32_32x32x16_bf16(k0_, qr[0], zero16, 0, 0, 0); sv = __builtin_amdgcn_mfma_f32_32x32x16_bf16(k1_, qr[1], sv, 0, 0, 0); \
    sv = __builtin_amdgcn_mfma_f32_32x32x16_bf16(k2_, qr[2], sv, 0, 0, 0); sv = __builtin_amdgcn_mfma_f32_32x32x16_bf16(k3_, qr[3], sv, 0, 0, 0); \
    if ((T) >= Tnear0) { const int dl_ = dl0 - 512 * (T); _Pragma("unroll") for (int r = 0; r < 16; ++r) { const int c_ = (r & 3) + 8 * (r >> 2); sv[r] = __builtin_amdgcn_exp2f(sv[r] + tab[(h) * 115 + 1 + min(max(dl_ - 16 * c_, -1), 113)]); } } \
    else { _Pragma("unroll") for (int r = 0; r < 16; ++r) sv[r] = __builtin_amdgcn_exp2f(sv[r] + b31[h]); } } while (0)
  float U[3][32]; float l[3];
#pragma unroll
  for (int h = 0; h < 3; ++h) {
    const bf16_t* Qh = HB + ((size_t)(24 + g * 3 + h) * M_ + (size_t)b * T_ + tq0) * 64;
    bf16x8 qr[4];
#pragma unroll
    for (int d0 = 0; d0 < 4; ++d0) qr[d0] = *reinterpret_cast<const bf16x8*>(Qh + (size_t)r32 * 64 + d0 * 16 + hi * 8);
    float lh = 0.f, carry = 0.f;
    if (half == 1 && T0 < T1) { f32x16 sv; TK_SCORES(T0 - 1, h, sv); carry = __shfl_xor(sv[15], 32); }
#define TK_FINISH(tt_, sv_) do { float body[4], pt[4], a_ = 0.f; \
        _Pragma("unroll") for (int g4 = 0; g4 < 4; ++g4) { const float s3 = (sv_[4 * g4] + sv_[4 * g4 + 1]) + sv_[4 * g4 + 2]; body[g4] = 2.f * s3 + sv_[4 * g4 + 3]; a_ += s3 + sv_[4 * g4 + 3]; } \
        lh += a_; \
        _Pragma("unroll") for (int k = 0; k < 4; ++k) pt[k] = __shfl_xor(sv_[4 * k + 3], 32); \
        U[h][(tt_) * 4 + 0] = body[0] + (hi ? pt[0] : carry); U[h][(tt_) * 4 + 1] = body[1] + (hi ? pt[1] : pt[0]); \
        U[h][(tt_) * 4 + 2] = body[2] + (hi ? pt[2] : pt[1]); U[h][(tt_) * 4 + 3] = body[3] + (hi ? pt[3] : pt[2]); \
        carry = pt[3]; } while (0)
#pragma unroll
    for (int tp = 0; tp < 4; ++tp) {
      const int T = T0 + 2 * tp;
      if (T + 1 < T1 && T + 1 < Tnear0) {
        const att::lds_cptr ka_ = kp0 + (T >> 1) * 8192 + (T & 1) * 512, kb_ = kp0 + ((T + 1) >> 1) * 8192 + ((T + 1) & 1) * 512;
        f32x16 sa, sb;
        { const bf16x8 a0 = *(const __attribute__((address_space(3))) bf16x8*)(ka_), a1 = *(const __attribute__((address_space(3))) bf16x8*)(ka_ + 2048), a2 = *(const __attribute__((address_space(3))) bf16x8*)(ka_ + 4096), a3 = *(const __attribute__((address_space(3))) bf16x8*)(ka_ + 6144);
          const bf16x8 b0 = *(const __attribute__((address_space(3))) bf16x8*)(kb_), b1 = *(const __attribute__((address_space(3))) bf16x8*)(kb_ + 2048), b2 = *(const __attribute__((address_space(3))) bf16x8*)(kb_ + 4096), b3 = *(const __attribute__((address_space(3))) bf16x8*)(kb_ + 6144);
          sa = __builtin_amdgcn_mfma_f32_32x32x16_bf16(a0, qr[0], zero16, 0, 0, 0); sb = __builtin_amdgcn_mfma_f32_32x32x16_bf16(b0, qr[0], zero16, 0, 0, 0);
          sa = __builtin_amdgcn_mfma_f32_32x32x16_bf16(a1, qr[1], sa, 0, 0, 0);     sb = __builtin_amdgcn_mfma_f32_32x32x16_bf16(b1, qr[1], sb, 0, 0, 0);
          sa = __builtin_amdgcn_mfma_f32_32x32x16_bf16(a2, qr[2], sa, 0, 0, 0);     sb = __builtin_amdgcn_mfma_f32_32x32x16_bf16(b2, qr[2], sb, 0, 0, 0);
          sa = __builtin_amdgcn_mfma_f32_32x32x16_bf16(a3, qr[3], sa, 0, 0, 0);     sb = __builtin_amdgcn_mfma_f32_32x32x16_bf16(b3, qr[3], sb, 0, 0, 0); }
#pragma unroll
        for (int r = 0; r < 16; ++r) { sa[r] = __builtin_amdgcn_exp2f(sa[r] + b31[h]); sb[r] = __builtin_amdgcn_exp2f(sb[r] + b31[h]); }
        TK_FINISH(2 * tp, sa); TK_FINISH(2 * tp + 1, sb);
      } else {
        if (T < T1) { f32x16 sv; TK_SCORES(T, h, sv); TK_FINISH(2 * tp, sv); }
        else { U[h][tp * 8 + 0] = 0.f; U[h][tp * 8 + 1] = 0.f; U[h][tp * 8 + 2] = 0.f; U[h][tp * 8 + 3] = 0.f; }
        if (T + 1 < T1) { f32x16 sv; TK_SCORES(T + 1, h, sv); TK_FINISH(2 * tp + 1, sv); }
        else { U[h][tp * 8 + 4] = 0.f; U[h][tp * 8 + 5] = 0.f; U[h][tp * 8 + 6] = 0.f; U[h][tp * 8 + 7] = 0.f; }
      }
    }
#undef TK_FINISH
    l[h] = lh;
  }
  { float* ls = (float*)(lds + L_LSUM);
#pragma unroll
    for (int h = 0; h < 3; ++h) ls[((grp * 2 + half) * 3 + h) * 64 + lane] = l[h]; }
  __syncthreads();
  { const float* ls = (const float*)(lds + L_LSUM); float rl[3];
#pragma unroll
    for (int h = 0; h < 3; ++h) { float lt = ls[((grp * 2 + 0) * 3 + h) * 64 + lane] + ls[((grp * 2 + 1) * 3 + h) * 64 + lane]; lt += __shfl_xor(lt, 32); rl[h] = (lt > 0.f) ? 1.f / lt : 0.f; }
#pragma unroll
    for (int i = 0; i < 32; ++i) impw[i * 64 + lane] = (U[0][i] * rl[0] + U[1][i] * rl[1]) + U[2][i] * rl[2]; }
#undef TK_SCORES
  __syncthreads();
  {
    const int qq = 16 * half + (lane & 15), part = lane >> 4, srcw = part >> 1, shi = part & 1;
    const float* ip = (const float*)(lds + L_IMP) + (grp + 4 * srcw) * 2048 + qq + 32 * shi;
    const int tbase = srcw ? Th : 0;
    unsigned v[32];
#pragma unroll
    for (int i = 0; i < 32; ++i) { const int j = 8 * (tbase + (i >> 2)) + 2 * (i & 3) + shi; v[i] = (j >= 1 && j <= cur - 2) ? __float_as_uint(ip[i * 64]) : 0u; }
    unsigned tau = 0u;
    if (cur >= 16) {
      unsigned thr = 0x7fffffffu;
#pragma unroll 1
      for (int rnd = 0; rnd < 13; ++rnd) {
        unsigned m0 = 0u, m1 = 0u, m2 = 0u, m3 = 0u;
#pragma unroll
        for (int i = 0; i < 32; i += 4) { m0 = max(m0, (v[i] < thr) ? v[i] : 0u); m1 = max(m1, (v[i + 1] < thr) ? v[i + 1] : 0u); m2 = max(m2, (v[i + 2] < thr) ? v[i + 2] : 0u); m3 = max(m3, (v[i + 3] < thr) ? v[i + 3] : 0u); }
        unsigned m = max(max(m0, m1), max(m2, m3));
        m = max(m, (unsigned)__shfl_xor((int)m, 16)); m = max(m, (unsigned)__shfl_xor((int)m, 32));
        thr = m;
      }
      tau = thr;
    }
    unsigned w0 = 0u, w1 = 0u, w2 = 0u, w3 = 0u;
#pragma unroll
    for (int i = 0; i < 32; ++i) { const int j = 8 * (tbase + (i >> 2)) + 2 * (i & 3) + shi;
      const bool ok = (j >= 1 && j <= cur - 2) && (v[i] >= tau); const unsigned m = ok ? (1u << (j & 31)) : 0u; const int wq = j >> 5;
      w0 |= (wq == 0) ? m : 0u; w1 |= (wq == 1) ? m : 0u; w2 |= (wq == 2) ? m : 0u; w3 |= (wq == 3) ? m : 0u; }
    w0 |= (unsigned)__shfl_xor((int)w0, 16); w1 |= (unsigned)__shfl_xor((int)w1, 16); w2 |= (unsigned)__shfl_xor((int)w2, 16); w3 |= (unsigned)__shfl_xor((int)w3, 16);
    w0 |= (unsigned)__shfl_xor((int)w0, 32); w1 |= (unsigned)__shfl_xor((int)w1, 32); w2 |= (unsigned)__shfl_xor((int)w2, 32); w3 |= (unsigned)__shfl_xor((int)w3, 32);
#pragma unroll
    for (int f = 0; f < 3; ++f) { const int jf = (f == 0) ? 0 : (f == 1) ? cur - 1 : cur; if (jf >= 0) { const unsigned m = 1u << (jf & 31); const int wq = jf >> 5;
        w0 |= (wq == 0) ? m : 0u; w1 |= (wq == 1) ? m : 0u; w2 |= (wq == 2) ? m : 0u; w3 |= (wq == 3) ? m : 0u; } }
    if (part == 0) *(uint4*)((unsigned*)(p.ws + OFF_SELQ) + ((size_t)bg * T_ + tq0 + qq) * 4) = make_uint4(w0, w1, w2, w3);
  }
  __syncthreads();
}
__device__ __forceinline__ void nsa_unit(const Cx& cx, const P& p, int u, char* lds) {
  const int tid = cx.tid, lane = tid & 63, r32 = lane & 31, wid = tid >> 6;
  const int qb = 31 - u / 12, bgh = u % 12, b = bgh / 6, g = (bgh / 3) & 1, h = bgh % 3, head = g * 3 + h;
  const size_t rowb = (size_t)b * T_; const int q0 = qb * 256;
  const bf16_t* HB = (const bf16_t*)(p.ws + OFF_HB);
  const bf16_t* Qrows = HB + ((size_t)(24 + head) * M_ + rowb + q0) * 64;
  const float* gate0 = (const float*)(p.ws + OFF_GATES) + (rowb + q0) * 24 + head * 3;
  float* tabw = (float*)(lds + att::LDS_TAB);
  const float b31 = p.rel_bias[31 * 6 + head] * L2E;
  { const uint4 mq = *(const uint4*)((const unsigned*)(p.ws + OFF_SELQ) + ((size_t)(b * 2 + g) * T_ + q0 + wid * 32 + r32) * 4);
    unsigned* sw = (unsigned*)(lds + att::LDS_SELW) + wid * 128;
    const int nblk = 4 * qb + 4;
#pragma unroll
    for (int w4 = 0; w4 < 4; ++w4) { const unsigned w = (w4 == 0) ? mq.x : (w4 == 1) ? mq.y : (w4 == 2) ? mq.z : mq.w;
      if (32 * w4 < nblk) { for (int j = 0; j < 32; ++j) { const unsigned long long bal = __ballot((w >> j) & 1u); if (lane == 0) sw[32 * w4 + j] = (unsigned)bal; } } } }
  const float* btab = (const float*)(p.ws + OFF_BTAB) + head * 768;
  if (tid < 115) tabw[tid] = btab[tid];
  const int t0w = (qb >= 2) ? 4 * qb - 8 : 0;
  const bf16_t* Kwin = HB + ((size_t)(38 + g) * M_ + rowb + 64 * t0w) * 64; const bf16_t* Kcmp = (const bf16_t*)(p.ws + OFF_KC) + (size_t)(b * 2 + g) * 512 * 64;
  att::nsa_pass<0>(tid, Qrows, HB + ((size_t)(34 + g) * M_ + rowb) * 64, HB + ((size_t)(36 + g) * M_ + rowb) * 64, 4 * qb + 4, q0, b31, gate0 + 1, lds, true, false, Kwin);
  for (int i = tid; i < 514; i += NTHR) tabw[i] = btab[128 + i];
  { const int t0 = (qb >= 2) ? 4 * qb - 8 : 0;
    att::nsa_pass<1>(tid, Qrows, HB + ((size_t)(38 + g) * M_ + rowb + 64 * t0) * 64, HB + ((size_t)(40 + g) * M_ + rowb + 64 * t0) * 64, 4 * qb + 4 - t0, q0 - 64 * t0, b31, gate0 + 2, lds, false, true, Kcmp); }
  if (tid < 115) tabw[tid] = btab[tid];
  { const int nt = (qb < 16) ? 4 : (qb < 24) ? 6 : 8;
    att::nsa_pass<2>(tid, Qrows, (const bf16_t*)(p.ws + OFF_KC) + (size_t)(b * 2 + g) * 512 * 64, (const bf16_t*)(p.ws + OFF_VC) + (size_t)(b * 2 + g) * 512 * 64, nt, q0 - 31, b31, gate0, lds, false, true, nullptr); }
  { const float* stg = (const float*)(lds + att::LDS_OST) + wid * 2048;
    bf16_t* mixw = (bf16_t*)(p.ws + OFF_MIX) + (rowb + q0 + wid * 32) * D_ + 384 + head * 64;
#pragma unroll
    for (int i = 0; i < 4; ++i) { const int row = i * 8 + (lane >> 3), ch = lane & 7;
      const f32x4 a0 = *(const f32x4*)(stg + row * 64 + ch * 8), a1 = *(const f32x4*)(stg + row * 64 + ch * 8 + 4);
      u32x4 w; w.x = pk2(a0[0], a0[1]); w.y = pk2(a0[2], a0[3]); w.z = pk2(a1[0], a1[1]); w.w = pk2(a1[2], a1[3]);
      *(u32x4*)(mixw + (size_t)row * D_ + ch * 8) = w; }
    asm volatile("s_waitcnt lgkmcnt(0)\n\ts_barrier" ::: "memory"); }
}
namespace mx {
using att::bf16x8; using att::s16x4; using att::f32x16; using att::lds_cptr;
#define MX_MFMA(a, b, c) __builtin_amdgcn_mfma_f32_32x32x16_bf16(a, b, c, 0, 0, 0)
__device__ __forceinline__ void dma_k_tile(const bf16_t* src, unsigned ldsaddr, int lane, int wid) { att::glds16(src + (size_t)lane * 64 + wid * 8, (unsigned)__builtin_amdgcn_readfirstlane(ldsaddr + wid * 1024)); }
__device__ __forceinline__ void dma_v_tile(const bf16_t* src, unsigned ldsaddr, int lane, int wid) { att::glds16(src + (size_t)(16 * (wid & 3) + (lane >> 2)) * 64 + (wid >> 2) * 32 + (lane & 3) * 8, (unsigned)__builtin_amdgcn_readfirstlane(ldsaddr + wid * 1024)); }
__device__ __forceinline__ int vlane_off(int lane) { return ((lane >> 4) & 1) * 32 + (lane & 3) * 8 + (4 * (lane >> 5) + ((lane & 15) >> 2)) * 64; }
__device__ __forceinline__ bf16x8 vfrag(lds_cptr vp, int i) { const s16x4 lo = att::vtr(vp + (i >> 2) * 4096 + (i & 3) * 1024), hi = att::vtr(vp + (i >> 2) * 4096 + (i & 3) * 1024 + 512);
  return (bf16x8){lo[0], lo[1], lo[2], lo[3], hi[0], hi[1], hi[2], hi[3]}; }
__device__ __forceinline__ bf16x8 kfrag(lds_cptr kp, int d0, int n) { return *(const __attribute__((address_space(3))) bf16x8*)(kp + d0 * 2048 + n * 512); }
#define MX_WAIT_ALL() asm volatile("s_waitcnt vmcnt(0) lgkmcnt(0)\n\ts_barrier" ::: "memory")
__device__ __forceinline__ float loggamma2(int h) { return log2f(1.f - exp2f(-5.f - (float)h)); }

__device__ __forceinline__ void ret_kv_unit(const Cx& cx, const P& p, int layer, int u, char* lds) {
  const int tid = cx.tid, lane = tid & 63, r32 = lane & 31, hi = lane >> 5, wid = cx.wv;
  const int bh = u >> 5, cp = u & 31, b = bh / 6, h = bh % 6;
  const size_t r0 = (size_t)b * T_ + cp * 256;
  const bf16_t* HB = (const bf16_t*)(p.ws + OFF_HB);
  const bf16_t* Kp = HB + ((size_t)(6 + h) * M_ + r0) * 64; const bf16_t* Vp = HB + ((size_t)(12 + h) * M_ + r0) * 64;
  const unsigned lds0 = (unsigned)(uintptr_t)lds;
#pragma unroll
  for (int i = 0; i < 4; ++i) { dma_v_tile(Vp + (size_t)i * 4096, lds0 + i * 8192, lane, wid); dma_v_tile(Kp + (size_t)i * 4096, lds0 + 32768 + i * 8192, lane, wid); }
  MX_WAIT_ALL();
  const int ch = wid >> 2, eb = (wid >> 1) & 1, db = wid & 1;
  f32x16 acc = f32x16{};
#pragma unroll
  for (int kt = 0; kt < 2; ++kt) { const lds_cptr vv = (lds_cptr)(uintptr_t)(lds0 + (ch * 2 + kt) * 8192) + vlane_off(lane), vk = vv + 32768;
#pragma unroll
    for (int ks = 0; ks < 4; ++ks) acc = MX_MFMA(vfrag(vv, 4 * eb + ks), vfrag(vk, 4 * db + ks), acc); }
  const float sc = exp2f(127.f * loggamma2(h));
  float* ST = (float*)(p.ws + OFF_RS) + ((size_t)bh * 64 + cp * 2 + ch) * 4096;
#pragma unroll
  for (int r = 0; r < 16; ++r) __hip_atomic_store(ST + (32 * eb + att::crow(r, hi)) * 64 + 32 * db + r32, acc[r] * sc, __ATOMIC_RELAXED, __HIP_MEMORY_SCOPE_AGENT);
  MX_WAIT_ALL();
  if (tid == 0) hand_publish((unsigned*)(p.ws + OFF_CTR) + 768 + layer * 64);
}
__device__ __forceinline__ void ret_scan(const Cx& cx, const P& p) {
  const float* __restrict__ ST = (const float*)(p.ws + OFF_RS); bf16_t* __restrict__ RT = (bf16_t*)(p.ws + OFF_RT);
  for (int i = cx.bid * NTHR + cx.tid; i < 12 * 4096; i += cx.G * NTHR) {
    const int bh = i >> 12, ed = i & 4095, h = bh % 6; const float lg = loggamma2(h), cd = exp2f(128.f * lg), g1 = exp2f(lg);
    const size_t o0 = (size_t)bh * 64 * 4096 + ed;
    float R = 0.f;
#pragma unroll
    for (int c0 = 0; c0 < 64; c0 += 16) {
      float kv[16];
#pragma unroll
      for (int k = 0; k < 16; ++k) kv[k] = __hip_atomic_load(ST + o0 + (size_t)(c0 + k) * 4096, __ATOMIC_RELAXED, __HIP_MEMORY_SCOPE_AGENT);
#pragma unroll
      for (int k = 0; k < 16; ++k) { RT[o0 + (size_t)(c0 + k) * 4096] = f2bf(R * g1); R = cd * R + kv[k]; }
    }
  }
}
__device__ __forceinline__ void ret_out_unit(const Cx& cx, const P& p, int u, char* lds) {
  const int tid = cx.tid, lane = tid & 63, r32 = lane & 31, hi = lane >> 5, wid = cx.wv;
  const int bh = u >> 5, cp = u & 31, b = bh / 6, h = bh % 6;
  const size_t r0 = (size_t)b * T_ + cp * 256;
  const bf16_t* HB = (const bf16_t*)(p.ws + OFF_HB);
  const bf16_t* Qp = HB + ((size_t)(0 + h) * M_ + r0) * 64; const bf16_t* Kp = HB + ((size_t)(6 + h) * M_ + r0) * 64;
  const bf16_t* Vp = HB + ((size_t)(12 + h) * M_ + r0) * 64; const bf16_t* Gp = HB + ((size_t)(18 + h) * M_ + r0) * 64;
  const unsigned lds0 = (unsigned)(uintptr_t)lds;
#pragma unroll
  for (int i = 0; i < 4; ++i) { dma_k_tile(Kp + (size_t)i * 4096, lds0 + i * 8192, lane, wid); dma_v_tile(Vp + (size_t)i * 4096, lds0 + 32768 + i * 8192, lane, wid); }
  const int ch = wid >> 2, rt = wid & 3, rw = ch * 128 + rt * 32;
  bf16x8 qr[4], rtf[2][4];
  const bf16_t* RT = (const bf16_t*)(p.ws + OFF_RT) + ((size_t)bh * 64 + cp * 2 + ch) * 4096;
#pragma unroll
  for (int d0 = 0; d0 < 4; ++d0) qr[d0] = *reinterpret_cast<const bf16x8*>(Qp + (size_t)(rw + r32) * 64 + d0 * 16 + hi * 8);
#pragma unroll
  for (int eb = 0; eb < 2; ++eb)
#pragma unroll
    for (int ks = 0; ks < 4; ++ks) rtf[eb][ks] = *reinterpret_cast<const bf16x8*>(RT + (size_t)(32 * eb + r32) * 64 + 16 * ks + 8 * hi);
  u32x4 gwv[4];
#pragma unroll
  for (int i = 0; i < 4; ++i) gwv[i] = *(const u32x4*)(Gp + (size_t)(rw + i * 8 + (lane >> 3)) * 64 + (lane & 7) * 8);
  MX_WAIT_ALL();
  f32x16 o[2]; o[0] = f32x16{}; o[1] = f32x16{};
  const f32x16 zero16 = f32x16{};
  const int n = rt * 32 + r32;
  for (int kt = 0; kt <= (rt >> 1); ++kt) {
    const int tile = ch * 2 + kt;
    const lds_cptr kp = (lds_cptr)(uintptr_t)(lds0 + tile * 8192) + hi * 1024 + r32 * 16;
    f32x16 p0 = MX_MFMA(kfrag(kp, 0, 0), qr[0], zero16), p1 = MX_MFMA(kfrag(kp, 0, 1), qr[0], zero16);
#pragma unroll
    for (int d0 = 1; d0 < 4; ++d0) { p0 = MX_MFMA(kfrag(kp, d0, 0), qr[d0], p0); p1 = MX_MFMA(kfrag(kp, d0, 1), qr[d0], p1); }
    if (kt == (rt >> 1)) {
#pragma unroll
      for (int r = 0; r < 16; ++r) { const int m = 64 * kt + att::crow(r, hi); if (m > n) p0[r] = 0.f; if (m + 32 > n) p1[r] = 0.f; }
    }
    u32x4 pw0, pw1, pw2, pw3;
    pw0 = (u32x4){att::cvtpk(p0[0], p0[1]), att::cvtpk(p0[2], p0[3]), att::cvtpk(p0[4], p0[5]), att::cvtpk(p0[6], p0[7])};
    pw1 = (u32x4){att::cvtpk(p0[8], p0[9]), att::cvtpk(p0[10], p0[11]), att::cvtpk(p0[12], p0[13]), att::cvtpk(p0[14], p0[15])};
    pw2 = (u32x4){att::cvtpk(p1[0], p1[1]), att::cvtpk(p1[2], p1[3]), att::cvtpk(p1[4], p1[5]), att::cvtpk(p1[6], p1[7])};
    pw3 = (u32x4){att::cvtpk(p1[8], p1[9]), att::cvtpk(p1[10], p1[11]), att::cvtpk(p1[12], p1[13]), att::cvtpk(p1[14], p1[15])};
    const lds_cptr vp = (lds_cptr)(uintptr_t)(lds0 + 32768 + tile * 8192) + vlane_off(lane);
#pragma unroll
    for (int d0 = 0; d0 < 2; ++d0) {
      o[d0] = MX_MFMA(__builtin_bit_cast(bf16x8, pw0), vfrag(vp, 4 * d0 + 0), o[d0]); o[d0] = MX_MFMA(__builtin_bit_cast(bf16x8, pw1), vfrag(vp, 4 * d0 + 1), o[d0]);
      o[d0] = MX_MFMA(__builtin_bit_cast(bf16x8, pw2), vfrag(vp, 4 * d0 + 2), o[d0]); o[d0] = MX_MFMA(__builtin_bit_cast(bf16x8, pw3), vfrag(vp, 4 * d0 + 3), o[d0]); }
  }
#pragma unroll
  for (int eb = 0; eb < 2; ++eb)
#pragma unroll
    for (int ks = 0; ks < 4; ++ks) o[eb] = MX_MFMA(qr[ks], rtf[eb][ks], o[eb]);
  float* stg = (float*)(lds + 65536) + wid * 2048;
#pragma unroll
  for (int r = 0; r < 16; ++r) { const int orow = att::crow(r, hi); stg[orow * 64 + r32] = o[0][r]; stg[orow * 64 + 32 + r32] = o[1][r]; }
  asm volatile("s_waitcnt lgkmcnt(0)" ::: "memory");
  bf16_t* mix = (bf16_t*)(p.ws + OFF_MIX) + (r0 + rw) * D_ + h * 64;
#pragma unroll
  for (int i = 0; i < 4; ++i) { const int row = i * 8 + (lane >> 3), c8 = lane & 7;
    const f32x4 a0 = *(const f32x4*)(stg + row * 64 + c8 * 8), a1 = *(const f32x4*)(stg + row * 64 + c8 * 8 + 4);
    float ss = (a0[0] * a0[0] + a0[1] * a0[1]) + (a0[2] * a0[2] + a0[3] * a0[3]) + (a1[0] * a1[0] + a1[1] * a1[1]) + (a1[2] * a1[2] + a1[3] * a1[3]);
    ss += __shfl_xor(ss, 1); ss += __shfl_xor(ss, 2); ss += __shfl_xor(ss, 4);
    const float rs = rsqrtf(ss * (1.f / 64.f) + EPS);
    const u32x4 gw = gwv[i];
    float gv[8] = {__uint_as_float(gw.x << 16), __uint_as_float(gw.x & 0xffff0000u), __uint_as_float(gw.y << 16), __uint_as_float(gw.y & 0xffff0000u),
                   __uint_as_float(gw.z << 16), __uint_as_float(gw.z & 0xffff0000u), __uint_as_float(gw.w << 16), __uint_as_float(gw.w & 0xffff0000u)};
    float ov[8] = {a0[0], a0[1], a0[2], a0[3], a1[0], a1[1], a1[2], a1[3]};
#pragma unroll
    for (int k = 0; k < 8; ++k) ov[k] = ov[k] * rs * (gv[k] * sigmoidf(gv[k]));
    u32x4 w; w.x = pk2(ov[0], ov[1]); w.y = pk2(ov[2], ov[3]); w.z = pk2(ov[4], ov[5]); w.w = pk2(ov[6], ov[7]);
    *(u32x4*)(mix + (size_t)row * D_ + c8 * 8) = w; }
  MX_WAIT_ALL();
}
__device__ __forceinline__ void gmlp_unit(const Cx& cx, const P& p, int layer, int u, char* lds) {
  const int tid = cx.tid, lane = tid & 63, r32 = lane & 31, hi = lane >> 5, wid = cx.wv;
  const int g = u & 3, bc = u >> 2; const size_t r0 = (size_t)bc * 128;
  const bf16_t* HB = (const bf16_t*)(p.ws + OFF_HB);
  const bf16_t* Up = HB + ((size_t)(42 + g) * M_ + r0) * 64; const bf16_t* Vp = HB + ((size_t)(46 + g) * M_ + r0) * 64;
  const unsigned lds0 = (unsigned)(uintptr_t)lds;
  dma_v_tile(Vp, lds0, lane, wid); dma_v_tile(Vp + 4096, lds0 + 8192, lane, wid);
  const int rt = wid & 3, dh = wid >> 2;
  const bf16_t* Wr = (const bf16_t*)(p.ws + OFF_WSB) + ((size_t)(layer * 4 + g) * 128 + rt * 32 + r32) * 128;
  u32x4 uwv[2]; float bsv[2];
#pragma unroll
  for (int i = 0; i < 2; ++i) { const int t = rt * 32 + i * 16 + (lane >> 2); uwv[i] = *(const u32x4*)(Up + (size_t)t * 64 + dh * 32 + (lane & 3) * 8); bsv[i] = p.gm_b[(layer * 4 + g) * 128 + t]; }
  MX_WAIT_ALL();
  f32x16 acc = f32x16{};
  for (int ks = 0; ks < 2 * rt + 2; ++ks) {
    const uint2 alo = *(const uint2*)(Wr + 16 * ks + 4 * hi), ahi = *(const uint2*)(Wr + 16 * ks + 8 + 4 * hi);
    const u32x4 aw = (u32x4){alo.x, alo.y, ahi.x, ahi.y};
    const lds_cptr vp = (lds_cptr)(uintptr_t)(lds0 + (ks >> 2) * 8192) + vlane_off(lane);
    acc = MX_MFMA(__builtin_bit_cast(bf16x8, aw), vfrag(vp, 4 * dh + (ks & 3)), acc);
  }
  float* stg = (float*)(lds + 16384) + wid * 1024;
#pragma unroll
  for (int r = 0; r < 16; ++r) stg[att::crow(r, hi) * 32 + r32] = acc[r];
  asm volatile("s_waitcnt lgkmcnt(0)" ::: "memory");
  bf16_t* mix = (bf16_t*)(p.ws + OFF_MIX) + (r0 + rt * 32) * D_ + 768 + g * 64 + dh * 32;
#pragma unroll
  for (int i = 0; i < 2; ++i) { const int row = i * 16 + (lane >> 2), c8 = lane & 3, t = rt * 32 + row;
    const f32x4 a0 = *(const f32x4*)(stg + row * 32 + c8 * 8), a1 = *(const f32x4*)(stg + row * 32 + c8 * 8 + 4);
    const float bias = bsv[i];
    const u32x4 uw = uwv[i];
    u32x4 w; w.x = pk2(__uint_as_float(uw.x << 16) * (a0[0] + bias), __uint_as_float(uw.x & 0xffff0000u) * (a0[1] + bias));
    w.y = pk2(__uint_as_float(uw.y << 16) * (a0[2] + bias), __uint_as_float(uw.y & 0xffff0000u) * (a0[3] + bias));
    w.z = pk2(__uint_as_float(uw.z << 16) * (a1[0] + bias), __uint_as_float(uw.z & 0xffff0000u) * (a1[1] + bias));
    w.w = pk2(__uint_as_float(uw.w << 16) * (a1[2] + bias), __uint_as_float(uw.w & 0xffff0000u) * (a1[3] + bias));
    *(u32x4*)(mix + (size_t)row * D_ + c8 * 8) = w; }
  MX_WAIT_ALL();
}
__device__ __forceinline__ void cmp_unit(const Cx& cx, const P& p, int layer, int u, char* lds) {
  const int tid = cx.tid, lane = tid & 63, r32 = lane & 31, hi = lane >> 5, wid = cx.wv;
  const int nt = u & 15, bgj = u >> 4, bg = bgj >> 1, j = bgj & 1, b = bg >> 1, g = bg & 1;
  const int nrow = min(nt * 32 + r32, 510);
  const bf16_t* xf = (const bf16_t*)(p.ws + OFF_HB) + ((size_t)(30 + j * 2 + g) * M_ + (size_t)b * T_) * 64 + (size_t)nrow * 1024;
  const bf16_t* W1T = (const bf16_t*)(p.ws + OFF_W1T) + (size_t)(layer * 2 + j) * 64 * 2048;
  bf16x8 w2f[2][2][2];
  if (wid == 0) { const bf16_t* wf = (const bf16_t*)(p.ws + OFF_W2F) + (size_t)(layer * 2 + j) * 4096 + lane * 8;
#pragma unroll
    for (int q = 0; q < 8; ++q) w2f[q >> 2][(q >> 1) & 1][q & 1] = *reinterpret_cast<const bf16x8*>(wf + q * 512); }
  f32x16 acc[2]; acc[0] = f32x16{}; acc[1] = f32x16{};
#pragma unroll 8
  for (int ks = 0; ks < 16; ++ks) { const int i0 = 256 * wid + 16 * ks + 8 * hi;
    const bf16x8 bx = *reinterpret_cast<const bf16x8*>(xf + i0);
    const bf16x8 a0 = *reinterpret_cast<const bf16x8*>(W1T + (size_t)r32 * 2048 + i0), a1 = *reinterpret_cast<const bf16x8*>(W1T + (size_t)(32 + r32) * 2048 + i0);
    acc[0] = MX_MFMA(a0, bx, acc[0]); acc[1] = MX_MFMA(a1, bx, acc[1]); }
  float* red = (float*)lds;
#pragma unroll
  for (int fb = 0; fb < 2; ++fb)
#pragma unroll
    for (int r = 0; r < 16; ++r) red[((wid * 2 + fb) * 16 + r) * 64 + lane] = acc[fb][r];
  MX_WAIT_ALL();
  {
    const float* c1 = (const float*)(p.ws + OFF_C1) + (layer * 2 + j) * 64;
    const int fb = wid >> 2, r0 = 4 * (wid & 3);
#pragma unroll
    for (int rr = 0; rr < 4; ++rr) { const int r = r0 + rr; float a = c1[32 * fb + att::crow(r, hi)];
#pragma unroll
      for (int w = 0; w < 8; ++w) a += red[((w * 2 + fb) * 16 + r) * 64 + lane];
      red[16384 + (fb * 16 + r) * 64 + lane] = gelu_tanh(a); } }
  MX_WAIT_ALL();
  if (wid == 0) {
    bf16x8 hb[2][2];
#pragma unroll
    for (int fb = 0; fb < 2; ++fb)
#pragma unroll
      for (int s2 = 0; s2 < 2; ++s2) { float hv[8];
#pragma unroll
        for (int k = 0; k < 8; ++k) hv[k] = red[16384 + (fb * 16 + 8 * s2 + k) * 64 + lane];
        const u32x4 w = (u32x4){att::cvtpk(hv[0], hv[1]), att::cvtpk(hv[2], hv[3]), att::cvtpk(hv[4], hv[5]), att::cvtpk(hv[6], hv[7])};
        hb[fb][s2] = __builtin_bit_cast(bf16x8, w); }
    f32x16 oc[2]; oc[0] = f32x16{}; oc[1] = f32x16{};
#pragma unroll
    for (int eb = 0; eb < 2; ++eb)
#pragma unroll
      for (int fb = 0; fb < 2; ++fb)
#pragma unroll
        for (int s2 = 0; s2 < 2; ++s2) oc[eb] = MX_MFMA(w2f[eb][fb][s2], hb[fb][s2], oc[eb]);
    if (j == 0) { float ss = 0.f;
#pragma unroll
      for (int eb = 0; eb < 2; ++eb)
#pragma unroll
        for (int r = 0; r < 16; ++r) ss += oc[eb][r] * oc[eb][r];
      ss += __shfl_xor(ss, 32);
      const float rs = rsqrtf(ss * (1.f / 64.f) + EPS);
#pragma unroll
      for (int eb = 0; eb < 2; ++eb)
#pragma unroll
        for (int r = 0; r < 16; ++r) oc[eb][r] *= rs * p.k_gain[(layer * 3 + 0) * 64 + 32 * eb + att::crow(r, hi)]; }
    bf16_t* dst = (bf16_t*)(p.ws + (j == 0 ? OFF_KC : OFF_VC)) + ((size_t)bg * 512 + nt * 32 + r32) * 64;
    const bool real = (nt * 32 + r32) < 511;
    if (real) {
#pragma unroll
      for (int eb = 0; eb < 2; ++eb)
#pragma unroll
        for (int r4 = 0; r4 < 4; ++r4)
        { const unsigned long long w = (unsigned long long)pk2(oc[eb][4 * r4], oc[eb][4 * r4 + 1]) | ((unsigned long long)pk2(oc[eb][4 * r4 + 2], oc[eb][4 * r4 + 3]) << 32);
          unsigned long long* q8 = (unsigned long long*)(dst + 32 * eb + att::crow(4 * r4, hi));
          if (j == 0) __hip_atomic_store(q8, w, __ATOMIC_RELAXED, __HIP_MEMORY_SCOPE_AGENT); else *q8 = w; } }
    if (j == 0) { asm volatile("s_waitcnt vmcnt(0)" ::: "memory"); if (lane == 0) hand_publish((unsigned*)(p.ws + OFF_CTR) + 512 + layer * 64 + bg * 16); }
  }
  MX_WAIT_ALL();
}
#undef MX_MFMA
}

__device__ __forceinline__ void ph_mix1(const Cx& cx, const P& p, int layer, char* lds, int rank, int nranks) {
  for (int item = rank; item < 128 + 384; item += nranks) {
    Cx c2 = cx; c2.tid = cx.wv * 64 + lane_id(); asm volatile("" : "+v"(c2.tid));
    if (item < 128) mx::cmp_unit(c2, p, layer, item, lds); else mx::ret_kv_unit(c2, p, layer, item - 128, lds);
  }
}
__device__ __forceinline__ void ph_mix2(const Cx& cx, const P& p, int layer, char* lds) {
  const int u0 = (cx.bid < 64) ? 192 + cx.bid : cx.bid - 64;
  for (int u = u0; u < 256; u += 256) { Cx c2 = cx; c2.tid = cx.wv * 64 + lane_id(); asm volatile("" : "+v"(c2.tid)); topk_unit(c2, p, layer, u, lds); }
  if (cx.bid >= 160) { if (cx.wv == 0 && lane_id() == 0) hand_wait((unsigned*)(p.ws + OFF_CTR) + 768 + layer * 64, 384u); __syncthreads();
    Cx c3 = cx; c3.bid = cx.bid - 160; c3.G = 96; mx::ret_scan(c3, p); }
  if (layer == 0) convert_weights(p, (LAS unsigned char*)lds, cx.wv, lane_id(), cx.bid * 8 + cx.wv, cx.G * 8, 6400, 8576);
}
__device__ __forceinline__ void ph_mix3(const Cx& cx, const P& p, int layer, char* lds) {
  const int nconv = (layer == 0) ? 148 : 0;
  unsigned* ctr = (unsigned*)(p.ws + OFF_CTR) + layer * 64;
  int* slot = (int*)(lds + 131072);
  for (;;) {
    __syncthreads();
    if (cx.wv == 0 && lane_id() == 0) *slot = (int)atomicAdd(ctr, 1u);
    __syncthreads();
    const int item = __builtin_amdgcn_readfirstlane(*slot);
    if (item >= 384 + 384 + 512 + nconv) break;
    Cx c2 = cx; c2.tid = cx.wv * 64 + lane_id(); asm volatile("" : "+v"(c2.tid));
    if (item < 384) nsa_unit(c2, p, item, lds); else if (item < 768) mx::ret_out_unit(c2, p, item - 384, lds);
    else if (item < 1280) mx::gmlp_unit(c2, p, layer, item - 768, lds);
    else { const int c0 = 1664 + (item - 1280) * 32; convert_weights(p, (LAS unsigned char*)lds, cx.wv, lane_id(), cx.wv, 8, c0, min(c0 + 32, 6400)); }
  }
}
typedef unsigned gu32_t;
#define XB_TMO      128
#define XB_XCNT(j)  (256  + 64 * (j))
#define XB_XSUB(j)  (1280 + 64 * (j))
#define XB_XGEN(j)  (2304 + 64 * (j))
#define XB_TOP      3328
#define XB_TOPGEN   3392
#define XCD_BAR_WORDS 3456
#define XB_SPIN_CAP (1u << 18)

__device__ __forceinline__ unsigned xb_ld(unsigned* p)              { return __hip_atomic_load(p, __ATOMIC_RELAXED, __HIP_MEMORY_SCOPE_AGENT); }
__device__ __forceinline__ unsigned xb_add(unsigned* p, unsigned v) { return __hip_atomic_fetch_add(p, v, __ATOMIC_RELAXED, __HIP_MEMORY_SCOPE_AGENT); }
__device__ __forceinline__ unsigned xb_xcc_id() { return (unsigned)__builtin_amdgcn_s_getreg((3 << 11) | 20) & 0xFu; }
#define XB_SPIN(cond, bar) do { unsigned _sp = 0; while (cond) { __builtin_amdgcn_s_sleep(1); \
    if ((++_sp & 255u) == 0u) { if (xb_ld(&(bar)[XB_TMO])) break; if (_sp > XB_SPIN_CAP) { atomicAdd(&(bar)[XB_TMO], 1u); break; } } } } while (0)

struct XcdBarrier {
    unsigned* bar; unsigned x;
    volatile LAS unsigned* st;
    int wv;
};

__device__ __forceinline__ XcdBarrier xcd_barrier_post(unsigned* bar, volatile LAS unsigned* st, int wv) {
    XcdBarrier b; b.bar = bar; b.x = xb_xcc_id(); b.st = st; b.wv = wv;
    if (wv == 0 && lane_id() == 0) (void)xb_add(&bar[XB_XCNT(b.x)], 1u);
    return b;
}
__device__ __forceinline__ void xcd_barrier_complete(unsigned* bar, unsigned x, unsigned& nloc, unsigned& nx) {
    const unsigned G = gridDim.x * gridDim.y * gridDim.z;
    unsigned sum, cnt, mine, sp = 0u;
    for (;;) {
        sum = 0u; cnt = 0u; mine = 0u;
#pragma unroll
        for (unsigned j = 0; j < 16; ++j) { const unsigned c = xb_ld(&bar[XB_XCNT(j)]); sum += c; cnt += (c > 0u) ? 1u : 0u; mine = (j == x) ? c : mine; }
        if (sum == G) break;
        __builtin_amdgcn_s_sleep(1);
        if ((++sp & 255u) == 0u) { if (xb_ld(&bar[XB_TMO])) break; if (sp > XB_SPIN_CAP) { atomicAdd(&bar[XB_TMO], 1u); break; } }
    }
    nloc = mine > 0u ? mine : 1u; nx = cnt > 0u ? cnt : 1u;
}

__device__ __forceinline__ void xcd_barrier(const XcdBarrier& b) {
    asm volatile("s_waitcnt vmcnt(0)" ::: "memory");
    __syncthreads();
    if (b.wv == 0 && lane_id() == 0) {
        unsigned* bar = b.bar;
        __builtin_amdgcn_s_waitcnt(0);
        unsigned nloc = b.st[0], nx = b.st[1];
        if (nloc == 0u) { xcd_barrier_complete(bar, b.x, nloc, nx); b.st[0] = nloc; b.st[1] = nx; }
        const unsigned old = xb_add(&bar[XB_XSUB(b.x)], 1u);
        const unsigned gen = old / nloc;
        if (old + 1u == (gen + 1u) * nloc) {
            __builtin_amdgcn_fence(__ATOMIC_RELEASE, "agent");
            asm volatile("s_waitcnt vmcnt(0)" ::: "memory");
            const unsigned og = xb_add(&bar[XB_TOP], 1u);
            const unsigned tg = og / nx;
            if (og + 1u == (tg + 1u) * nx) xb_add(&bar[XB_TOPGEN], 1u);
            else XB_SPIN(xb_ld(&bar[XB_TOPGEN]) == tg, bar);
            __builtin_amdgcn_fence(__ATOMIC_ACQUIRE, "agent");
            xb_add(&bar[XB_XGEN(b.x)], 1u);
            asm volatile("s_waitcnt vmcnt(0)" ::: "memory");
        } else {
            XB_SPIN(xb_ld(&bar[XB_XGEN(b.x)]) == gen, bar);
            __builtin_amdgcn_fence(__ATOMIC_ACQUIRE, "agent");
            asm volatile("s_waitcnt vmcnt(0)" ::: "memory");
        }
    }
    __syncthreads();
}

__global__ void __launch_bounds__(NTHR, 2) k_mega(P pk) {
  extern __shared__ __attribute__((aligned(16))) unsigned char lds_raw[];
  LAS unsigned char* lds = (LAS unsigned char*)lds_raw;
  float* sm = (float*)lds_raw;
  const int wave_s = __builtin_amdgcn_readfirstlane((int)threadIdx.x >> 6);
  { volatile LAS unsigned* bst = (volatile LAS unsigned*)(lds + 131072 + 64);
    if (threadIdx.x < 2) bst[threadIdx.x] = 0u;
    __syncthreads();
    (void)xcd_barrier_post((unsigned*)(pk.ws + OFF_BAR), bst, wave_s); }
#define GSYNC() do { kargp_t kb_ = (kargp_t)__builtin_amdgcn_kernarg_segment_ptr(); asm volatile("" : "+s"(kb_)); XcdBarrier xb_; xb_.bar = (unsigned*)(kb_->ws + OFF_BAR); xb_.x = xb_xcc_id(); \
    xb_.st = (volatile LAS unsigned*)(lds + 131072 + 64); xb_.wv = wave_s; xcd_barrier(xb_); } while (0)
#define LOADP(p, k) do { p.x = k->x; p.attn_norm = k->attn_norm; p.w_in = k->w_in; p.w_out = k->w_out; p.q_gain = k->q_gain; p.k_gain = k->k_gain; p.cmp_pe = k->cmp_pe; p.cmp_w1 = k->cmp_w1; p.cmp_w2 = k->cmp_w2; \
    p.gm_ws = k->gm_ws; p.gm_b = k->gm_b; p.ffn_norm = k->ffn_norm; p.w_gu = k->w_gu; p.w_down = k->w_down; p.rel_bias = k->rel_bias; p.out = k->out; p.ws = k->ws; } while (0)
  typedef const __attribute__((address_space(4))) P* kargp_t;
#define PB Cx cx; P p; { int t_ = wave_s * 64 + lane_id(), b_ = blockIdx.x; kargp_t k_ = (kargp_t)__builtin_amdgcn_kernarg_segment_ptr(); asm volatile("" : "+v"(t_), "+s"(b_), "+s"(k_)); LOADP(p, k_); cx.tid = t_; cx.bid = b_; cx.G = gridDim.x; cx.wv = wave_s; }
  { PB; ph_prologue(cx, p, lds); }
  GSYNC();
#pragma unroll 1
  for (int layer = 0; layer < 2; ++layer) {
    { PB; pg8::Gemm g{(const bf16_t*)(p.ws + OFF_XB), (const bf16_t*)(p.ws + OFF_WIN) + (size_t)layer * NPROJ * D_, M_, 3072, D_}; pg8::StaticOrder S; S.init(M_, 3072, cx.G, cx.bid);
      EpiProj E{(const float*)(p.ws + OFF_SSQ), (bf16_t*)(p.ws + OFF_HB), (float*)(p.ws + OFF_GATES), (const float2*)(p.ws + OFF_ROPE), p.q_gain + layer * 64, p.k_gain + layer * 192};
      pg8::gemm_phase<EpiProj, pg8::StaticOrder, PG8_ALIGN, PG8_SP2>(lds, g, S, E, cx.tid); }
    GSYNC();
    { PB; if (cx.bid < 64) {
        pg8::Gemm g2{(const bf16_t*)(p.ws + OFF_XB), (const bf16_t*)(p.ws + OFF_WIN) + (size_t)layer * NPROJ * D_, M_, NPROJ, D_}; pg8::OneUnit S2{cx.bid, 12, true};
        EpiProj E{(const float*)(p.ws + OFF_SSQ), (bf16_t*)(p.ws + OFF_HB), (float*)(p.ws + OFF_GATES), (const float2*)(p.ws + OFF_ROPE), p.q_gain + layer * 64, p.k_gain + layer * 192};
        pg8::gemm_phase<EpiProj, pg8::OneUnit, false, PG8_SP2>(lds, g2, S2, E, cx.tid);
      } else ph_mix1(cx, p, layer, (char*)lds_raw, cx.bid - 64, cx.G - 64); }
    { PB; ph_mix2(cx, p, layer, (char*)lds_raw); } GSYNC();
    { PB; ph_mix3(cx, p, layer, (char*)lds_raw); } GSYNC();
    { PB; pg8::Gemm g{(const bf16_t*)(p.ws + OFF_MIX), (const bf16_t*)(p.ws + OFF_WO) + (size_t)layer * D_ * D_, M_, D_, D_}; pg8::StaticOrder S; S.init(M_, D_, cx.G, cx.bid);
      EpiRes E{(layer == 0) ? p.x : nullptr, nullptr, (bf16_t*)(p.ws + OFF_XB), (float*)(p.ws + OFF_SSQ)};
      pg8::gemm_phase<EpiRes, pg8::StaticOrder, PG8_ALIGN, PG8_SP2>(lds, g, S, E, cx.tid); }
    GSYNC();
    { PB; pg8::Gemm g{(const bf16_t*)(p.ws + OFF_XB), (const bf16_t*)(p.ws + OFF_WGU) + (size_t)layer * 2 * DFF * D_, M_, 2 * DFF, D_}; pg8::StaticOrder S; S.init(M_, 2 * DFF, cx.G, cx.bid);
      EpiGU E{(const float*)(p.ws + OFF_SSQ), (bf16_t*)(p.ws + OFF_ACT)};
      pg8::gemm_phase<EpiGU, pg8::StaticOrder, PG8_ALIGN, PG8_SP2>(lds, g, S, E, cx.tid);
      { const int c0 = (cx.G > 128) ? 128 : 0; if (layer == 0 && cx.bid >= c0) convert_weights(p, lds, cx.wv, cx.tid & 63, (cx.bid - c0) * 8 + cx.wv, (cx.G - c0) * 8, 8576, 12800); } }
    GSYNC();
    { PB; pg8::Gemm g{(const bf16_t*)(p.ws + OFF_ACT), (const bf16_t*)(p.ws + OFF_WD) + (size_t)layer * D_ * DFF, M_, D_, DFF}; pg8::StaticOrder S; S.init(M_, D_, cx.G, cx.bid);
      EpiRes E{nullptr, (layer == 1) ? p.out : nullptr, (bf16_t*)(p.ws + OFF_XB), (float*)(p.ws + OFF_SSQ)};
      pg8::gemm_phase<EpiRes, pg8::StaticOrder, PG8_ALIGN, PG8_SP2>(lds, g, S, E, cx.tid); }
    GSYNC();
  }
}

extern "C" void kernel_launch(void* const* d_in, const int* in_sizes, int n_in, void* d_out, int out_size, void* d_ws, size_t ws_size, hipStream_t stream) {
  P p{};
  p.x = (const float*)d_in[0]; p.attn_norm = (const float*)d_in[1]; p.w_in = (const float*)d_in[2]; p.w_out = (const float*)d_in[3];
  p.q_gain = (const float*)d_in[4]; p.k_gain = (const float*)d_in[5]; p.cmp_pe = (const float*)d_in[6]; p.cmp_w1 = (const float*)d_in[7];
  p.cmp_w2 = (const float*)d_in[8]; p.gm_ws = (const float*)d_in[9]; p.gm_b = (const float*)d_in[10]; p.ffn_norm = (const float*)d_in[11];
  p.w_gu = (const float*)d_in[12]; p.w_down = (const float*)d_in[13]; p.rel_bias = (const float*)d_in[14];
  p.out = (float*)d_out; p.ws = (unsigned char*)d_ws;
  static int grid = 0;
  if (!grid) {
    (void)hipFuncSetAttribute((const void*)k_mega, hipFuncAttributeMaxDynamicSharedMemorySize, LDS_BYTES);
    int dev = 0, cus = 0, per_cu = 0;
    (void)hipGetDevice(&dev);
    (void)hipDeviceGetAttribute(&cus, hipDeviceAttributeMultiprocessorCount, dev);
    (void)hipOccupancyMaxActiveBlocksPerMultiprocessor(&per_cu, (const void*)k_mega, NTHR, LDS_BYTES);
    if (per_cu < 1) per_cu = 1;
    grid = cus;
  }
  (void)hipMemsetAsync((char*)d_ws + OFF_BAR, 0, 16384, stream);
  void* args[] = {&p};
  hipError_t e = hipLaunchCooperativeKernel((const void*)k_mega, dim3(grid), dim3(NTHR), args, LDS_BYTES, stream);
  if (e != hipSuccess) fprintf(stderr, "cooperative launch failed: %s (grid %d)\n", hipGetErrorString(e), grid);
}
```

Measured before the change: 1.364 ms.

## Batch epilogue rstd loads, mask NSA probs, prefetch work items, simplify grid barrier

The GEMM epilogues now load all eight row RMS scales up front, and the RoPE table is prefetched one row ahead. The NSA pass gains a per-tile class check so the bias hook only runs on boundary tiles and fully masked tiles are zeroed with a bitmask. Its softmax denominator is now computed with an MFMA against a ones vector instead of scalar sums. The mix3 work loop prefetches the next queue slot inside each unit, and the cmp constant reduction and weight conversion are moved between phases. The grid barrier now uses a single monotonic top counter, and the final GSYNC after the last layer is dropped. Together these touch many unrelated parts, which risks ordering bugs in the new barrier and prefetch protocol.

```diff
diff --git a/kernel.hip b/kernel.hip
--- a/kernel.hip
+++ b/kernel.hip
@@ -253,6 +253,13 @@
   t += __shfl_xor(t, 16); t += __shfl_xor(t, 32);
   return rsqrtf(t * (1.f / D_) + EPS);
 }
+__device__ __forceinline__ void unit_rstd(const float* __restrict__ ssq, int row0, int fq, float (&rstd)[8]) {
+  f32x4 sv[8];
+#pragma unroll
+  for (int i = 0; i < 8; ++i) sv[i] = *(const f32x4*)(ssq + (size_t)(row0 + (i >> 2) * 128 + (i & 3) * 16) * 16 + 4 * fq);
+#pragma unroll
+  for (int i = 0; i < 8; ++i) { float t = (sv[i][0] + sv[i][1]) + (sv[i][2] + sv[i][3]); t += __shfl_xor(t, 16); t += __shfl_xor(t, 32); rstd[i] = rsqrtf(t * (1.f / D_) + EPS); }
+}
 struct EpiProj {
   static constexpr bool PERM = true, AFTER_DRAIN = false;
   const float* ssq; bf16_t* HB; float* gates; const float2* rope; const float* q_gain; const float* k_gain;
@@ -262,17 +269,24 @@
     bf16_t* __restrict__ HB = this->HB; float* __restrict__ gates = this->gates;
     float gv[2][8];
     if (TYPE == 2) {
+      asm volatile("" : "+v"(sc));
 #pragma unroll
       for (int bj = 0; bj < 2; ++bj)
 #pragma unroll
         for (int i = 0; i < 8; ++i) gv[bj][i] = gn[32 * bj + 8 * fq + i] * sc;
     }
+    const int row0 = u.pm * 256 + wr * 64 + fr;
+    float rstd8[8]; unit_rstd(ssq, row0, fq, rstd8);
+    f32x4 tn[4];
+    if (TYPE == 0) { const f32x4* tb = (const f32x4*)(rope + (size_t)(row0 & (T_ - 1)) * 32 + 8 * fq);
+#pragma unroll
+      for (int i = 0; i < 4; ++i) tn[i] = tb[i]; }
 #pragma unroll
     for (int ai = 0; ai < 2; ++ai)
 #pragma unroll
       for (int m = 0; m < 4; ++m) {
-        const int row = u.pm * 256 + ai * 128 + wr * 64 + m * 16 + fr;
-        const float rstd = row_rstd(ssq, row, fq);
+        const int row = row0 + ai * 128 + m * 16;
+        const float rstd = rstd8[ai * 4 + m];
         float v[2][8];
 #pragma unroll
         for (int bj = 0; bj < 2; ++bj)
@@ -281,10 +295,15 @@
 #pragma unroll
             for (int e = 0; e < 4; ++e) v[bj][4 * n + e] = acc[ai][bj][m][n][e] * rstd;
         if (TYPE == 0) {
-          const float2* tb = rope + (size_t)(row & (T_ - 1)) * 32 + 8 * fq;
+          f32x4 tc[4];
+#pragma unroll
+          for (int i = 0; i < 4; ++i) tc[i] = tn[i];
+          if (ai * 4 + m < 7) { const int rown = row0 + ((ai * 4 + m + 1) >> 2) * 128 + ((ai * 4 + m + 1) & 3) * 16; const f32x4* tb = (const f32x4*)(rope + (size_t)(rown & (T_ - 1)) * 32 + 8 * fq);
+#pragma unroll
+            for (int i = 0; i < 4; ++i) tn[i] = tb[i]; }
           const float scr = sc * __builtin_amdgcn_exp2f((float)(row & 127) * dec_l2);
 #pragma unroll
-          for (int i = 0; i < 8; ++i) { const float2 cs = tb[i]; const float x1 = v[0][i], x2 = v[1][i]; v[0][i] = (x1 * cs.x - x2 * cs.y) * scr; v[1][i] = (x2 * cs.x + x1 * cs.y) * scr; }
+          for (int i = 0; i < 8; ++i) { const float csx = tc[i >> 1][2 * (i & 1)], csy = tc[i >> 1][2 * (i & 1) + 1]; const float x1 = v[0][i], x2 = v[1][i]; v[0][i] = (x1 * csx - x2 * csy) * scr; v[1][i] = (x2 * csx + x1 * csy) * scr; }
         }
         if (TYPE == 3 || TYPE == 4) {
 #pragma unroll
@@ -369,12 +388,14 @@
   __device__ __forceinline__ void operator()(const f32x4 (&acc)[2][2][4][2], const pg8::Unit& u, int wr, int wc, int fr_in, int fq_in) const {
     int fr = fr_in, fq = fq_in; asm volatile("" : "+v"(fr), "+v"(fq));
     const float* __restrict__ ssq = this->ssq; bf16_t* __restrict__ act = this->act;
+    const int row0 = u.pm * 256 + wr * 64 + fr;
+    float rstd8[8]; unit_rstd(ssq, row0, fq, rstd8);
 #pragma unroll
     for (int ai = 0; ai < 2; ++ai)
 #pragma unroll
       for (int m = 0; m < 4; ++m) {
-        const int row = u.pm * 256 + ai * 128 + wr * 64 + m * 16 + fr;
-        const float rstd = row_rstd(ssq, row, fq);
+        const int row = row0 + ai * 128 + m * 16;
+        const float rstd = rstd8[ai * 4 + m];
         float a[8];
 #pragma unroll
         for (int n = 0; n < 2; ++n)
@@ -446,11 +467,26 @@
     if (lane < 16) { ssq[(size_t)r * 16 + lane] = (lane == 0) ? sa : 0.f; if (r2 < M_) ssq[(size_t)r2 * 16 + lane] = (lane == 0) ? sb : 0.f; }
   }
   if (cx.bid == 0) for (int i = tid; i < 1024; i += NTHR) ((unsigned*)(p.ws + OFF_CTR))[i] = 0u;
-  for (int it = gw; it < 256; it += NGW) { const int mj = it >> 6, vb = (it >> 5) & 1, kb = it & 31;
+  const int rot = 1664 % NGW, gwr = (gw >= rot) ? gw - rot : gw + NGW - rot;
+  for (int it = gwr; it < 256; it += NGW) { const int mj = it >> 6, vb = (it >> 5) & 1, kb = it & 31;
     transpose_item(p.cmp_w1 + (size_t)mj * 2048 * 64, 2048, 64, nullptr, (bf16_t*)(p.ws + OFF_W1T) + (size_t)mj * 64 * 2048, vb * 32, vb * 32, 32, kb * 64, scr, lane); }
-  for (int it = gw; it < 256; it += NGW) { const int mj = it >> 6, f = it & 63; const float* w1 = p.cmp_w1 + (size_t)mj * 2048 * 64 + f; const float* pe = p.cmp_pe + (size_t)mj * 2048;
-    float a = 0.f; for (int i = lane; i < 2048; i += 64) a += pe[i] * w1[(size_t)i * 64];
-    a = wave_sum(a); if (lane == 0) ((float*)(p.ws + OFF_C1))[it] = a; }
+  if (cx.bid >= cx.G - 4) {
+    const int mj = cx.bid - (cx.G - 4), rg = lane >> 4, fc = (lane & 15) * 4;
+    const float* w1 = p.cmp_w1 + (size_t)mj * 2048 * 64; const float* pe = p.cmp_pe + (size_t)mj * 2048;
+    f32x4 acc = {0.f, 0.f, 0.f, 0.f};
+#pragma unroll 16
+    for (int k = 0; k < 64; ++k) { const int i = wave * 256 + k * 4 + rg; const f32x4 w = *(const f32x4*)(w1 + (size_t)i * 64 + fc); const float pv = pe[i]; acc += w * pv; }
+#pragma unroll
+    for (int e = 0; e < 4; ++e) { acc[e] += __shfl_xor(acc[e], 16); acc[e] += __shfl_xor(acc[e], 32); }
+    LAS float* red = (LAS float*)(lds + 135168);
+    if (lane < 16) { red[wave * 64 + fc] = acc[0]; red[wave * 64 + fc + 1] = acc[1]; red[wave * 64 + fc + 2] = acc[2]; red[wave * 64 + fc + 3] = acc[3]; }
+    __syncthreads();
+    if (tid < 64) { float a = 0.f;
+#pragma unroll
+      for (int w = 0; w < 8; ++w) a += red[w * 64 + tid];
+      ((float*)(p.ws + OFF_C1))[mj * 64 + tid] = a; }
+    __syncthreads();
+  }
   for (int i = cx.bid * NTHR + tid; i < 6 * 768; i += cx.G * NTHR) { const int hd = i / 768, k = i % 768; float v = 0.f;
     if (k < 115) v = (k == 0) ? -1e30f : p.rel_bias[t5_bucket(k - 1) * 6 + hd] * 1.4426950408889634f;
     else if (k >= 128 && k < 642) { const int kk = k - 128; v = (kk == 0 || kk == 513) ? -1e30f : p.rel_bias[t5_bucket(kk - 1) * 6 + hd] * 1.4426950408889634f; }
@@ -502,7 +538,7 @@
 
 template <int MODE>
 __device__ __forceinline__ void nsa_pass(const int tid, const bf16_t* Qrows, const bf16_t* __restrict__ Kt0, const bf16_t* __restrict__ Vt0, const int NT, const int dq, const float b31,
-                                         const float* gate, char* lds, const bool first, const bool preK = false, const bf16_t* __restrict__ nextK = nullptr) {
+                                         const float* gate, char* lds, const bool first, att::bf16x8 (&qr)[4], const bool preK = false, const bf16_t* __restrict__ nextK = nullptr) {
   constexpr int S = (MODE == 2) ? 16 : 1, IMAX = (MODE == 1) ? 512 : 113; constexpr float REF = 8.f;
   const int lane = tid & 63, r32 = lane & 31, hi = lane >> 5; const int wid = __builtin_amdgcn_readfirstlane(tid >> 6);
   const bf16_t* Qw = Qrows + (size_t)(wid * QBLK) * 64;
@@ -517,26 +553,31 @@
   const lds_cptr vp0 = (lds_cptr)(uintptr_t)lds0 + LDS_V + ((lane >> 4) & 1) * 32 + (lane & 3) * 8 + (4 * hi + ((lane & 15) >> 2)) * 64;
   const lds_cptr kp0 = (lds_cptr)(uintptr_t)lds0 + LDS_K + hi * 1024 + r32 * 16;
   if (!preK) { DMA_K(0, 0); DMA_V(0, 0); DMA_K(1, SLOTB); } else { DMA_V(0, 0); }
-  bf16x8 qr[4];
-#pragma unroll
-  for (int d0 = 0; d0 < 4; ++d0) qr[d0] = *reinterpret_cast<const bf16x8*>(&Qw[(size_t)r32 * 64 + d0 * 16 + hi * 8]);
-  float l_reg = 0.f; f32x16 o[2]; o[0] = f32x16{}; o[1] = f32x16{};
-  f32x16 zero16 = f32x16{}; PIN(zero16);
+  if (first) {
+#pragma unroll
+    for (int d0 = 0; d0 < 4; ++d0) qr[d0] = *reinterpret_cast<const bf16x8*>(&Qw[(size_t)r32 * 64 + d0 * 16 + hi * 8]);
+  }
+  f32x16 o[2], o2; o[0] = f32x16{}; o[1] = f32x16{}; o2 = f32x16{};
+  const f32x16 zero16 = f32x16{};
+  bf16x8 ones; _Pragma("unroll") for (int r = 0; r < 8; ++r) ones[r] = (short)0x3f80; PIN(ones);
+  unsigned mk;
   const int qrel = wid * QBLK + r32;
   const int dlq = dq + qrel - S * 4 * hi;
+  const int dwv = dq + 32 * wid;
+#define HCLASS(t) (((dwv + 31 - S * 64 * (t)) < 0 || (MODE == 1 && (dwv - S * (64 * (t) + 63)) >= 512)) ? 0 : \
+                   (((dwv - S * (64 * (t) + 63)) >= 113 && (MODE != 1 || (dwv + 31 - S * 64 * (t)) < 512)) ? 1 : 2))
   f32x16 pA0, pA1, pB0, pB1; bf16x8 kf[8]; s16x4 vlo[8], vhi[8]; u32x4 pw0, pw1, pw2, pw3;
   int sl_prev = 0, sl_cur = 0, sl_next = SLOTB;
 #define ROT() do { sl_prev = sl_cur; sl_cur = sl_next; sl_next = (sl_next == 2 * SLOTB) ? 0 : sl_next + SLOTB; } while (0)
-#define EX(v) __builtin_amdgcn_exp2f((v) + nmh)
+#define EX(v) __builtin_amdgcn_exp2f(v)
 #define SELBIT(t) ((MODE == 0) ? (((selw[(t)] >> r32) & 1u) != 0u) : true)
   if (!preK) { DMA_K(2, 2 * SLOTB); WAIT_BAR(3); } else { WAIT_BAR(1); }
   _Pragma("unroll") for (int d0 = 0; d0 < 4; ++d0) kload2(kf, kp0, d0);
   pA0 = MFMA(kf[0], qr[0], zero16); pA1 = MFMA(kf[1], qr[0], zero16); pA0 = MFMA(kf[2], qr[1], pA0); pA1 = MFMA(kf[3], qr[1], pA1);
   pA0 = MFMA(kf[4], qr[2], pA0); pA1 = MFMA(kf[5], qr[2], pA1); pA0 = MFMA(kf[6], qr[3], pA0); pA1 = MFMA(kf[7], qr[3], pA1);
-  { const bool band0 = (MODE != 0) || (NT < 8);
-    if (band0) bias_hook<S, IMAX>(pA0, pA1, dlq, tab);
-    const float bc = band0 ? 0.f : b31; const bool sb = SELBIT(0);
-    const float nmh = sb ? bc - REF : NEGBIG;
+  { const bool band0 = (MODE != 0) || (NT < 8); const int hc0 = band0 ? HCLASS(0) : 1;
+    if (hc0 == 2) bias_hook<S, IMAX>(pA0, pA1, dlq, tab);
+    mk = (SELBIT(0) && (hc0 != 0)) ? 0xffffffffu : 0u;
 #pragma unroll
     for (int r = 0; r < 16; ++r) { pA0[r] = EX(pA0[r]); pA1[r] = EX(pA1[r]); } }
   WAIT_BAR(0);
@@ -548,28 +589,25 @@
 #define VFR(i) (bf16x8){vlo[i][0], vlo[i][1], vlo[i][2], vlo[i][3], vhi[i][0], vhi[i][1], vhi[i][2], vhi[i][3]}
 #define VRD(i) do { vlo[i] = vtr(vp_ + (((i) >> 2) * 4096 + ((i) & 3) * 1024)); vhi[i] = vtr(vp_ + (((i) >> 2) * 4096 + ((i) & 3) * 1024 + 512)); } while (0)
 #define KRD(G, d0) do { if (G) { kload2(kf, kp0 + sl_next, d0); SBAR(); } } while (0)
-#define GAPA(MF, a0, a1, a2, a3, W0, W1, PW) do { MF; sacc += a0; sacc += a1; sacc += a2; sacc += a3; W0; W1; PIN(PW); PIN(sacc); SBAR(); } while (0)
-#define GAPB(MF, X, i) do { MF; X[i] = EX(X[i]); X[i + 1] = EX(X[i + 1]); X[i + 2] = EX(X[i + 2]); X[i + 3] = EX(X[i + 3]); PIN(X); SBAR(); } while (0)
+#define GAPA(MF, W0, W1, PW) do { MF; W0; W1; PIN(PW); SBAR(); } while (0)
+#define GAPT(k, X, b) do { o[0] = MFMA(PAF(k), VFR(k), o[0]); X[b] = EX(X[b]); X[b + 1] = EX(X[b + 1]); X[b + 2] = EX(X[b + 2]); PIN(X); SBAR(); \
+    o[1] = MFMA(PAF(k), VFR(4 + (k)), o[1]); X[b + 3] = EX(X[b + 3]); X[b + 4] = EX(X[b + 4]); X[b + 5] = EX(X[b + 5]); PIN(X); SBAR(); \
+    o2 = MFMA(PAF(k), ones, o2); X[b + 6] = EX(X[b + 6]); X[b + 7] = EX(X[b + 7]); PIN(X); SBAR(); } while (0)
 #define STEP(C0, C1, P0, P1, t, MASK, GK, GV, GL) do { SBAR(); \
-    const lds_cptr vp_ = vp0 + sl_prev; \
-    VRD(0); SBAR(); float sacc = P0[0] + P0[1]; \
-                    GAPA(C0 = MFMA(kf[0], qr[0], zero16), P0[2], P0[3], P0[4], P0[5],     pw0[0] = PKW(P0, 0),  pw0[1] = PKW(P0, 2),  pw0); \
-    VRD(4); SBAR(); GAPA(C1 = MFMA(kf[1], qr[0], zero16), P0[6], P0[7], P0[8], P0[9],     pw0[2] = PKW(P0, 4),  pw0[3] = PKW(P0, 6),  pw0); \
-    VRD(1); SBAR(); GAPA(C0 = MFMA(kf[2], qr[1], C0),    P0[10], P0[11], P0[12], P0[13], pw1[0] = PKW(P0, 8),  pw1[1] = PKW(P0, 10), pw1); \
-    VRD(5); SBAR(); GAPA(C1 = MFMA(kf[3], qr[1], C1),    P0[14], P0[15], P1[0], P1[1],   pw1[2] = PKW(P0, 12), pw1[3] = PKW(P0, 14), pw1); \
-    VRD(2); SBAR(); GAPA(C0 = MFMA(kf[4], qr[2], C0),    P1[2], P1[3], P1[4], P1[5],     pw2[0] = PKW(P1, 0),  pw2[1] = PKW(P1, 2),  pw2); \
-    VRD(6); SBAR(); GAPA(C1 = MFMA(kf[5], qr[2], C1),    P1[6], P1[7], P1[8], P1[9],     pw2[2] = PKW(P1, 4),  pw2[3] = PKW(P1, 6),  pw2); \
-    VRD(3); SBAR(); GAPA(C0 = MFMA(kf[6], qr[3], C0),    P1[10], P1[11], P1[12], P1[13], pw3[0] = PKW(P1, 8),  pw3[1] = PKW(P1, 10), pw3); \
-    VRD(7); SBAR(); GAPA(C1 = MFMA(kf[7], qr[3], C1),    P1[14], P1[15], 0.f, 0.f,       pw3[2] = PKW(P1, 12), pw3[3] = PKW(P1, 14), pw3); \
-    l_reg += sacc; \
+    const lds_cptr vp_ = vp0 + sl_prev; const unsigned sw_ = (MODE == 0) ? selw[(t)] : 0u;     \
+    VRD(0); SBAR(); GAPA(C0 = MFMA(kf[0], qr[0], zero16), pw0[0] = PKW(P0, 0) & mk,  pw0[1] = PKW(P0, 2) & mk,  pw0); \
+    VRD(4); SBAR(); GAPA(C1 = MFMA(kf[1], qr[0], zero16), pw0[2] = PKW(P0, 4) & mk,  pw0[3] = PKW(P0, 6) & mk,  pw0); \
+    VRD(1); SBAR(); GAPA(C0 = MFMA(kf[2], qr[1], C0),    pw1[0] = PKW(P0, 8) & mk,  pw1[1] = PKW(P0, 10) & mk, pw1); \
+    VRD(5); SBAR(); GAPA(C1 = MFMA(kf[3], qr[1], C1),    pw1[2] = PKW(P0, 12) & mk, pw1[3] = PKW(P0, 14) & mk, pw1); \
+    VRD(2); SBAR(); GAPA(C0 = MFMA(kf[4], qr[2], C0),    pw2[0] = PKW(P1, 0) & mk,  pw2[1] = PKW(P1, 2) & mk,  pw2); \
+    VRD(6); SBAR(); GAPA(C1 = MFMA(kf[5], qr[2], C1),    pw2[2] = PKW(P1, 4) & mk,  pw2[3] = PKW(P1, 6) & mk,  pw2); \
+    VRD(3); SBAR(); GAPA(C0 = MFMA(kf[6], qr[3], C0),    pw3[0] = PKW(P1, 8) & mk,  pw3[1] = PKW(P1, 10) & mk, pw3); \
+    VRD(7); SBAR(); GAPA(C1 = MFMA(kf[7], qr[3], C1),    pw3[2] = PKW(P1, 12) & mk, pw3[3] = PKW(P1, 14) & mk, pw3); \
     if (GK) DMA_K((t) + 3, sl_cur); if (GV) DMA_V((t) + 1, sl_next); \
-    if (MASK) bias_hook<S, IMAX>(C0, C1, dlq - S * 64 * (t), tab); \
-    const float bc_ = (MASK) ? 0.f : b31; const bool sb_ = SELBIT(t); \
-    const float nmh = sb_ ? bc_ - REF : NEGBIG; SBAR(); \
-    GAPB(o[0] = MFMA(PAF(0), VFR(0), o[0]), C0, 0);              GAPB(o[1] = MFMA(PAF(0), VFR(4), o[1]), C0, 4); \
-    KRD(GL, 0); GAPB(o[0] = MFMA(PAF(1), VFR(1), o[0]), C0, 8);  KRD(GL, 1); GAPB(o[1] = MFMA(PAF(1), VFR(5), o[1]), C0, 12); \
-    KRD(GL, 2); GAPB(o[0] = MFMA(PAF(2), VFR(2), o[0]), C1, 0);  KRD(GL, 3); GAPB(o[1] = MFMA(PAF(2), VFR(6), o[1]), C1, 4); \
-    GAPB(o[0] = MFMA(PAF(3), VFR(3), o[0]), C1, 8);              GAPB(o[1] = MFMA(PAF(3), VFR(7), o[1]), C1, 12); \
+    const int hc_ = (MASK) ? HCLASS(t) : 1; \
+    if (hc_ == 2) bias_hook<S, IMAX>(C0, C1, dlq - S * 64 * (t), tab); \
+    mk = (((MODE == 0) ? (((sw_ >> r32) & 1u) != 0u) : true) && (hc_ != 0)) ? 0xffffffffu : 0u; SBAR(); \
+    GAPT(0, C0, 0); KRD(GL, 0); KRD(GL, 1); GAPT(1, C0, 8); KRD(GL, 2); KRD(GL, 3); GAPT(2, C1, 0); GAPT(3, C1, 8); \
     } while (0)
   int t = 1;
   if (MODE == 0) {
@@ -586,23 +624,20 @@
   if (nextK) { const bf16_t* nk = nextK + (size_t)lane * 64 + wid * 8;
     glds16(nk, (unsigned)__builtin_amdgcn_readfirstlane(kdst)); glds16(nk + 4096, (unsigned)__builtin_amdgcn_readfirstlane(kdst + SLOTB)); glds16(nk + 8192, (unsigned)__builtin_amdgcn_readfirstlane(kdst + 2 * SLOTB)); }
   STEP(pB0, pB1, pA0, pA1, NT - 1, true, false, false, false);
-  { float sacc = pB0[0] + pB0[1];
-#pragma unroll
-    for (int r = 2; r < 16; ++r) sacc += pB0[r];
-#pragma unroll
-    for (int r = 0; r < 16; ++r) sacc += pB1[r];
-    l_reg += sacc;
-    pw0 = (u32x4){PKW(pB0, 0), PKW(pB0, 2), PKW(pB0, 4), PKW(pB0, 6)}; pw1 = (u32x4){PKW(pB0, 8), PKW(pB0, 10), PKW(pB0, 12), PKW(pB0, 14)};
-    pw2 = (u32x4){PKW(pB1, 0), PKW(pB1, 2), PKW(pB1, 4), PKW(pB1, 6)}; pw3 = (u32x4){PKW(pB1, 8), PKW(pB1, 10), PKW(pB1, 12), PKW(pB1, 14)};
+  { pw0 = (u32x4){PKW(pB0, 0) & mk, PKW(pB0, 2) & mk, PKW(pB0, 4) & mk, PKW(pB0, 6) & mk}; pw1 = (u32x4){PKW(pB0, 8) & mk, PKW(pB0, 10) & mk, PKW(pB0, 12) & mk, PKW(pB0, 14) & mk};
+    pw2 = (u32x4){PKW(pB1, 0) & mk, PKW(pB1, 2) & mk, PKW(pB1, 4) & mk, PKW(pB1, 6) & mk}; pw3 = (u32x4){PKW(pB1, 8) & mk, PKW(pB1, 10) & mk, PKW(pB1, 12) & mk, PKW(pB1, 14) & mk};
     const lds_cptr vp_ = vp0 + sl_cur; _Pragma("unroll") for (int i = 0; i < 8; ++i) VRD(i);
     o[0] = MFMA(PAF(0), VFR(0), o[0]); o[1] = MFMA(PAF(0), VFR(4), o[1]); o[0] = MFMA(PAF(1), VFR(1), o[0]); o[1] = MFMA(PAF(1), VFR(5), o[1]);
-    o[0] = MFMA(PAF(2), VFR(2), o[0]); o[1] = MFMA(PAF(2), VFR(6), o[1]); o[0] = MFMA(PAF(3), VFR(3), o[0]); o[1] = MFMA(PAF(3), VFR(7), o[1]); }
-  { auto rr = __builtin_amdgcn_permlane32_swap(__float_as_uint(l_reg), __float_as_uint(l_reg), false, false); l_reg = __uint_as_float(rr[0]) + __uint_as_float(rr[1]); }
-  if (hi == 0) wsf[32 + r32] = (l_reg > 0.f) ? gate[(size_t)qrel * 24] / l_reg : 0.f;
+    o[0] = MFMA(PAF(2), VFR(2), o[0]); o[1] = MFMA(PAF(2), VFR(6), o[1]); o[0] = MFMA(PAF(3), VFR(3), o[0]); o[1] = MFMA(PAF(3), VFR(7), o[1]);
+    o2 = MFMA(PAF(0), ones, o2); o2 = MFMA(PAF(1), ones, o2); o2 = MFMA(PAF(2), ones, o2); o2 = MFMA(PAF(3), ones, o2); }
+  if (hi == 0) wsf[32 + r32] = gate[(size_t)qrel * 24];
   asm volatile("s_waitcnt lgkmcnt(0)" ::: "memory");
   float rli[16];
 #pragma unroll
   for (int r = 0; r < 16; ++r) rli[r] = wsf[32 + crow(r, hi)];
+  asm volatile("s_waitcnt lgkmcnt(0)" ::: "memory");
+#pragma unroll
+  for (int r = 0; r < 16; ++r) { const float q_ = rli[r] * __builtin_amdgcn_rcpf(o2[r]); rli[r] = (o2[r] > 0.f) ? q_ : 0.f; }
   float* stg = (float*)(lds + LDS_OST) + wid * 2048;
   if (first) {
 #pragma unroll
@@ -621,6 +656,7 @@
 #undef ROT
 #undef EX
 #undef SELBIT
+#undef HCLASS
 #undef PKW
 #undef PAF
 #undef VFR
@@ -628,7 +664,7 @@
 #undef KRD
 #undef ENDW
 #undef GAPA
-#undef GAPB
+#undef GAPT
 #undef STEP
 }
 #undef SBAR
@@ -765,7 +801,7 @@
   }
   __syncthreads();
 }
-__device__ __forceinline__ void nsa_unit(const Cx& cx, const P& p, int u, char* lds) {
+__device__ __forceinline__ void nsa_unit(const Cx& cx, const P& p, int u, char* lds, unsigned* qctr, int* qslot) {
   const int tid = cx.tid, lane = tid & 63, r32 = lane & 31, wid = tid >> 6;
   const int qb = 31 - u / 12, bgh = u % 12, b = bgh / 6, g = (bgh / 3) & 1, h = bgh % 3, head = g * 3 + h;
   const size_t rowb = (size_t)b * T_; const int q0 = qb * 256;
@@ -781,16 +817,18 @@
     for (int w4 = 0; w4 < 4; ++w4) { const unsigned w = (w4 == 0) ? mq.x : (w4 == 1) ? mq.y : (w4 == 2) ? mq.z : mq.w;
       if (32 * w4 < nblk) { for (int j = 0; j < 32; ++j) { const unsigned long long bal = __ballot((w >> j) & 1u); if (lane == 0) sw[32 * w4 + j] = (unsigned)bal; } } } }
   const float* btab = (const float*)(p.ws + OFF_BTAB) + head * 768;
-  if (tid < 115) tabw[tid] = btab[tid];
+  if (tid < 115) tabw[tid] = btab[tid] - b31;
   const int t0w = (qb >= 2) ? 4 * qb - 8 : 0;
   const bf16_t* Kwin = HB + ((size_t)(38 + g) * M_ + rowb + 64 * t0w) * 64; const bf16_t* Kcmp = (const bf16_t*)(p.ws + OFF_KC) + (size_t)(b * 2 + g) * 512 * 64;
-  att::nsa_pass<0>(tid, Qrows, HB + ((size_t)(34 + g) * M_ + rowb) * 64, HB + ((size_t)(36 + g) * M_ + rowb) * 64, 4 * qb + 4, q0, b31, gate0 + 1, lds, true, false, Kwin);
-  for (int i = tid; i < 514; i += NTHR) tabw[i] = btab[128 + i];
+  att::bf16x8 qfr[4];
+  att::nsa_pass<0>(tid, Qrows, HB + ((size_t)(34 + g) * M_ + rowb) * 64, HB + ((size_t)(36 + g) * M_ + rowb) * 64, 4 * qb + 4, q0, b31, gate0 + 1, lds, true, qfr, false, Kwin);
+  for (int i = tid; i < 514; i += NTHR) tabw[i] = btab[128 + i] - b31;
   { const int t0 = (qb >= 2) ? 4 * qb - 8 : 0;
-    att::nsa_pass<1>(tid, Qrows, HB + ((size_t)(38 + g) * M_ + rowb + 64 * t0) * 64, HB + ((size_t)(40 + g) * M_ + rowb + 64 * t0) * 64, 4 * qb + 4 - t0, q0 - 64 * t0, b31, gate0 + 2, lds, false, true, Kcmp); }
-  if (tid < 115) tabw[tid] = btab[tid];
+    att::nsa_pass<1>(tid, Qrows, HB + ((size_t)(38 + g) * M_ + rowb + 64 * t0) * 64, HB + ((size_t)(40 + g) * M_ + rowb + 64 * t0) * 64, 4 * qb + 4 - t0, q0 - 64 * t0, b31, gate0 + 2, lds, false, qfr, true, Kcmp); }
+  if (tid < 115) tabw[tid] = btab[tid] - b31;
   { const int nt = (qb < 16) ? 4 : (qb < 24) ? 6 : 8;
-    att::nsa_pass<2>(tid, Qrows, (const bf16_t*)(p.ws + OFF_KC) + (size_t)(b * 2 + g) * 512 * 64, (const bf16_t*)(p.ws + OFF_VC) + (size_t)(b * 2 + g) * 512 * 64, nt, q0 - 31, b31, gate0, lds, false, true, nullptr); }
+    att::nsa_pass<2>(tid, Qrows, (const bf16_t*)(p.ws + OFF_KC) + (size_t)(b * 2 + g) * 512 * 64, (const bf16_t*)(p.ws + OFF_VC) + (size_t)(b * 2 + g) * 512 * 64, nt, q0 - 31, b31, gate0, lds, false, qfr, true, nullptr); }
+  int qpre = 0; if (cx.wv == 0 && lane_id() == 0) qpre = (int)atomicAdd(qctr, 1u);
   { const float* stg = (const float*)(lds + att::LDS_OST) + wid * 2048;
     bf16_t* mixw = (bf16_t*)(p.ws + OFF_MIX) + (rowb + q0 + wid * 32) * D_ + 384 + head * 64;
 #pragma unroll
@@ -799,6 +837,7 @@
       u32x4 w; w.x = pk2(a0[0], a0[1]); w.y = pk2(a0[2], a0[3]); w.z = pk2(a1[0], a1[1]); w.w = pk2(a1[2], a1[3]);
       *(u32x4*)(mixw + (size_t)row * D_ + ch * 8) = w; }
     asm volatile("s_waitcnt lgkmcnt(0)\n\ts_barrier" ::: "memory"); }
+  if (cx.wv == 0 && lane_id() == 0) *qslot = qpre;
 }
 namespace mx {
 using att::bf16x8; using att::s16x4; using att::f32x16; using att::lds_cptr;
@@ -841,17 +880,14 @@
     const int bh = i >> 12, ed = i & 4095, h = bh % 6; const float lg = loggamma2(h), cd = exp2f(128.f * lg), g1 = exp2f(lg);
     const size_t o0 = (size_t)bh * 64 * 4096 + ed;
     float R = 0.f;
-#pragma unroll
-    for (int c0 = 0; c0 < 64; c0 += 16) {
-      float kv[16];
-#pragma unroll
-      for (int k = 0; k < 16; ++k) kv[k] = __hip_atomic_load(ST + o0 + (size_t)(c0 + k) * 4096, __ATOMIC_RELAXED, __HIP_MEMORY_SCOPE_AGENT);
-#pragma unroll
-      for (int k = 0; k < 16; ++k) { RT[o0 + (size_t)(c0 + k) * 4096] = f2bf(R * g1); R = cd * R + kv[k]; }
-    }
-  }
-}
-__device__ __forceinline__ void ret_out_unit(const Cx& cx, const P& p, int u, char* lds) {
+    float kv[64];
+#pragma unroll
+    for (int k = 0; k < 64; ++k) kv[k] = __hip_atomic_load(ST + o0 + (size_t)k * 4096, __ATOMIC_RELAXED, __HIP_MEMORY_SCOPE_AGENT);
+#pragma unroll
+    for (int k = 0; k < 64; ++k) { RT[o0 + (size_t)k * 4096] = f2bf(R * g1); R = cd * R + kv[k]; }
+  }
+}
+__device__ __forceinline__ void ret_out_unit(const Cx& cx, const P& p, int u, char* lds, unsigned* qctr, int* qslot) {
   const int tid = cx.tid, lane = tid & 63, r32 = lane & 31, hi = lane >> 5, wid = cx.wv;
   const int bh = u >> 5, cp = u & 31, b = bh / 6, h = bh % 6;
   const size_t r0 = (size_t)b * T_ + cp * 256;
@@ -906,6 +942,7 @@
 #pragma unroll
   for (int r = 0; r < 16; ++r) { const int orow = att::crow(r, hi); stg[orow * 64 + r32] = o[0][r]; stg[orow * 64 + 32 + r32] = o[1][r]; }
   asm volatile("s_waitcnt lgkmcnt(0)" ::: "memory");
+  int qpre = 0; if (wid == 0 && lane_id() == 0) qpre = (int)atomicAdd(qctr, 1u);
   bf16_t* mix = (bf16_t*)(p.ws + OFF_MIX) + (r0 + rw) * D_ + h * 64;
 #pragma unroll
   for (int i = 0; i < 4; ++i) { const int row = i * 8 + (lane >> 3), c8 = lane & 7;
@@ -921,9 +958,10 @@
     for (int k = 0; k < 8; ++k) ov[k] = ov[k] * rs * (gv[k] * sigmoidf(gv[k]));
     u32x4 w; w.x = pk2(ov[0], ov[1]); w.y = pk2(ov[2], ov[3]); w.z = pk2(ov[4], ov[5]); w.w = pk2(ov[6], ov[7]);
     *(u32x4*)(mix + (size_t)row * D_ + c8 * 8) = w; }
-  MX_WAIT_ALL();
-}
-__device__ __forceinline__ void gmlp_unit(const Cx& cx, const P& p, int layer, int u, char* lds) {
+  asm volatile("s_waitcnt lgkmcnt(0)\n\ts_barrier" ::: "memory");
+  if (wid == 0 && lane_id() == 0) *qslot = qpre;
+}
+__device__ __forceinline__ void gmlp_unit(const Cx& cx, const P& p, int layer, int u, char* lds, unsigned* qctr, int* qslot) {
   const int tid = cx.tid, lane = tid & 63, r32 = lane & 31, hi = lane >> 5, wid = cx.wv;
   const int g = u & 3, bc = u >> 2; const size_t r0 = (size_t)bc * 128;
   const bf16_t* HB = (const bf16_t*)(p.ws + OFF_HB);
@@ -947,6 +985,7 @@
 #pragma unroll
   for (int r = 0; r < 16; ++r) stg[att::crow(r, hi) * 32 + r32] = acc[r];
   asm volatile("s_waitcnt lgkmcnt(0)" ::: "memory");
+  int qpre = 0; if (wid == 0 && lane_id() == 0) qpre = (int)atomicAdd(qctr, 1u);
   bf16_t* mix = (bf16_t*)(p.ws + OFF_MIX) + (r0 + rt * 32) * D_ + 768 + g * 64 + dh * 32;
 #pragma unroll
   for (int i = 0; i < 2; ++i) { const int row = i * 16 + (lane >> 2), c8 = lane & 3, t = rt * 32 + row;
@@ -958,7 +997,8 @@
     w.z = pk2(__uint_as_float(uw.z << 16) * (a1[0] + bias), __uint_as_float(uw.z & 0xffff0000u) * (a1[1] + bias));
     w.w = pk2(__uint_as_float(uw.w << 16) * (a1[2] + bias), __uint_as_float(uw.w & 0xffff0000u) * (a1[3] + bias));
     *(u32x4*)(mix + (size_t)row * D_ + c8 * 8) = w; }
-  MX_WAIT_ALL();
+  asm volatile("s_waitcnt lgkmcnt(0)\n\ts_barrier" ::: "memory");
+  if (wid == 0 && lane_id() == 0) *qslot = qpre;
 }
 __device__ __forceinline__ void cmp_unit(const Cx& cx, const P& p, int layer, int u, char* lds) {
   const int tid = cx.tid, lane = tid & 63, r32 = lane & 31, hi = lane >> 5, wid = cx.wv;
@@ -1047,22 +1087,27 @@
   for (int u = u0; u < 256; u += 256) { Cx c2 = cx; c2.tid = cx.wv * 64 + lane_id(); asm volatile("" : "+v"(c2.tid)); topk_unit(c2, p, layer, u, lds); }
   if (cx.bid >= 160) { if (cx.wv == 0 && lane_id() == 0) hand_wait((unsigned*)(p.ws + OFF_CTR) + 768 + layer * 64, 384u); __syncthreads();
     Cx c3 = cx; c3.bid = cx.bid - 160; c3.G = 96; mx::ret_scan(c3, p); }
-  if (layer == 0) convert_weights(p, (LAS unsigned char*)lds, cx.wv, lane_id(), cx.bid * 8 + cx.wv, cx.G * 8, 6400, 8576);
 }
 __device__ __forceinline__ void ph_mix3(const Cx& cx, const P& p, int layer, char* lds) {
   const int nconv = (layer == 0) ? 148 : 0;
   unsigned* ctr = (unsigned*)(p.ws + OFF_CTR) + layer * 64;
   int* slot = (int*)(lds + 131072);
-  for (;;) {
-    __syncthreads();
-    if (cx.wv == 0 && lane_id() == 0) *slot = (int)atomicAdd(ctr, 1u);
-    __syncthreads();
-    const int item = __builtin_amdgcn_readfirstlane(*slot);
-    if (item >= 384 + 384 + 512 + nconv) break;
+  const int nitem = 384 + 384 + 512 + nconv;
+  __syncthreads();
+  if (cx.wv == 0 && lane_id() == 0) *slot = (int)atomicAdd(ctr, 1u);
+  __syncthreads();
+  int item = __builtin_amdgcn_readfirstlane(*slot);
+  while (item < nitem) {
     Cx c2 = cx; c2.tid = cx.wv * 64 + lane_id(); asm volatile("" : "+v"(c2.tid));
-    if (item < 384) nsa_unit(c2, p, item, lds); else if (item < 768) mx::ret_out_unit(c2, p, item - 384, lds);
-    else if (item < 1280) mx::gmlp_unit(c2, p, layer, item - 768, lds);
-    else { const int c0 = 1664 + (item - 1280) * 32; convert_weights(p, (LAS unsigned char*)lds, cx.wv, lane_id(), cx.wv, 8, c0, min(c0 + 32, 6400)); }
+    if (item < 384) { nsa_unit(c2, p, item, lds, ctr, slot);
+      asm volatile("s_waitcnt lgkmcnt(0)\n\ts_barrier" ::: "memory"); }
+    else if (item < 768) { mx::ret_out_unit(c2, p, item - 384, lds, ctr, slot); asm volatile("s_waitcnt lgkmcnt(0)\n\ts_barrier" ::: "memory"); }
+    else if (item < 768 + nconv) { const int c0 = 1664 + (item - 768) * 32; convert_weights(p, (LAS unsigned char*)lds, cx.wv, lane_id(), cx.wv, 8, c0, min(c0 + 32, 6400));
+      __syncthreads();
+      if (cx.wv == 0 && lane_id() == 0) *slot = (int)atomicAdd(ctr, 1u);
+      __syncthreads(); }
+    else { mx::gmlp_unit(c2, p, layer, item - 768 - nconv, lds, ctr, slot); asm volatile("s_waitcnt lgkmcnt(0)\n\ts_barrier" ::: "memory"); }
+    item = __builtin_amdgcn_readfirstlane(*slot);
   }
 }
 typedef unsigned gu32_t;
@@ -1114,23 +1159,17 @@
         __builtin_amdgcn_s_waitcnt(0);
         unsigned nloc = b.st[0], nx = b.st[1];
         if (nloc == 0u) { xcd_barrier_complete(bar, b.x, nloc, nx); b.st[0] = nloc; b.st[1] = nx; }
-        const unsigned old = xb_add(&bar[XB_XSUB(b.x)], 1u);
+        const unsigned old = __hip_atomic_fetch_add(&bar[XB_XSUB(b.x)], 1u, __ATOMIC_RELAXED, __HIP_MEMORY_SCOPE_WORKGROUP);
         const unsigned gen = old / nloc;
         if (old + 1u == (gen + 1u) * nloc) {
             __builtin_amdgcn_fence(__ATOMIC_RELEASE, "agent");
             asm volatile("s_waitcnt vmcnt(0)" ::: "memory");
-            const unsigned og = xb_add(&bar[XB_TOP], 1u);
-            const unsigned tg = og / nx;
-            if (og + 1u == (tg + 1u) * nx) xb_add(&bar[XB_TOPGEN], 1u);
-            else XB_SPIN(xb_ld(&bar[XB_TOPGEN]) == tg, bar);
-            __builtin_amdgcn_fence(__ATOMIC_ACQUIRE, "agent");
-            xb_add(&bar[XB_XGEN(b.x)], 1u);
-            asm volatile("s_waitcnt vmcnt(0)" ::: "memory");
-        } else {
-            XB_SPIN(xb_ld(&bar[XB_XGEN(b.x)]) == gen, bar);
-            __builtin_amdgcn_fence(__ATOMIC_ACQUIRE, "agent");
-            asm volatile("s_waitcnt vmcnt(0)" ::: "memory");
+            (void)xb_add(&bar[XB_TOP], 1u);
         }
+        { const unsigned target = (gen + 1u) * nx;
+          XB_SPIN((int)(xb_ld(&bar[XB_TOP]) - target) < 0, bar); }
+        __builtin_amdgcn_fence(__ATOMIC_ACQUIRE, "agent");
+        asm volatile("s_waitcnt vmcnt(0)" ::: "memory");
     }
     __syncthreads();
 }
@@ -1172,12 +1211,12 @@
     { PB; pg8::Gemm g{(const bf16_t*)(p.ws + OFF_XB), (const bf16_t*)(p.ws + OFF_WGU) + (size_t)layer * 2 * DFF * D_, M_, 2 * DFF, D_}; pg8::StaticOrder S; S.init(M_, 2 * DFF, cx.G, cx.bid);
       EpiGU E{(const float*)(p.ws + OFF_SSQ), (bf16_t*)(p.ws + OFF_ACT)};
       pg8::gemm_phase<EpiGU, pg8::StaticOrder, PG8_ALIGN, PG8_SP2>(lds, g, S, E, cx.tid);
-      { const int c0 = (cx.G > 128) ? 128 : 0; if (layer == 0 && cx.bid >= c0) convert_weights(p, lds, cx.wv, cx.tid & 63, (cx.bid - c0) * 8 + cx.wv, (cx.G - c0) * 8, 8576, 12800); } }
+      { const int c0 = (cx.G > 128) ? 128 : 0; if (layer == 0 && cx.bid >= c0) convert_weights(p, lds, cx.wv, cx.tid & 63, (cx.bid - c0) * 8 + cx.wv, (cx.G - c0) * 8, 6400, 12800); } }
     GSYNC();
     { PB; pg8::Gemm g{(const bf16_t*)(p.ws + OFF_ACT), (const bf16_t*)(p.ws + OFF_WD) + (size_t)layer * D_ * DFF, M_, D_, DFF}; pg8::StaticOrder S; S.init(M_, D_, cx.G, cx.bid);
       EpiRes E{nullptr, (layer == 1) ? p.out : nullptr, (bf16_t*)(p.ws + OFF_XB), (float*)(p.ws + OFF_SSQ)};
       pg8::gemm_phase<EpiRes, pg8::StaticOrder, PG8_ALIGN, PG8_SP2>(lds, g, S, E, cx.tid); }
-    GSYNC();
+    if (layer == 0) GSYNC();
   }
 }
 
```

After: 1.277 ms (median of 2 runs). 6.4% less time.
